# Optimization experiments

Hardware: AMD Instinct MI355X
Metric: run time of the kernel (lower is better)

The kernel has to match this reference:

```python
"""One inference step of a 4-layer hybrid causal decoder trunk (parallel gated branches).

Each layer: h = RMSNorm(x) -> one combined input projection whose columns are split among
four parallel token mixers (A: multi-scale retention, B: sliding-window GQA with attention
sinks and partial rotary, C: multi-scale causal pooling, D: HGRN2 gated linear recurrence);
each branch output is multiplied by its own SiLU gate path, projected to D_MODEL, weighted by a
per-channel sigmoid gate computed from h, summed, passed through one output projection,
RMS-normalised (sandwich post-norm) and added to the residual stream.

Inputs:
  x_prompt (BATCH, SEQ, D_MODEL), positions 0..SEQ-1, no prior state
  x_sample (DEC_BATCH, DEC_SEQ, D_MODEL), positions PAST_LEN..PAST_LEN+DEC_SEQ-1
  state_ret   (DEPTH, DEC_BATCH, H_A, DK_A, DV_A)      retention state
  cache_swa_k (DEPTH, DEC_BATCH, WINDOW, KV_B, HD_B)   last WINDOW rotated keys
  cache_swa_v (DEPTH, DEC_BATCH, WINDOW, KV_B, HD_B)   last WINDOW values
  state_pool  (DEPTH, DEC_BATCH, POOL_HIST, W_C)       last POOL_HIST pooling-branch inputs
  state_hgrn  (DEPTH, DEC_BATCH, H_D, DK_D, DV_D)      HGRN2 expanded state
  weights stacked over DEPTH (lower_bounds is the trunk-level HGRN2 lower-bound table).
Output tuple:
  (y_prompt (BATCH,SEQ,D_MODEL), y_sample (DEC_BATCH,DEC_SEQ,D_MODEL),
   ret_p (DEPTH,BATCH,H_A,DK_A,DV_A), k_p (DEPTH,BATCH,WINDOW,KV_B,HD_B),
   v_p (DEPTH,BATCH,WINDOW,KV_B,HD_B), pool_p (DEPTH,BATCH,POOL_HIST,W_C),
   hgrn_p (DEPTH,BATCH,H_D,DK_D,DV_D),
   ret_s, k_s, v_s, pool_s, hgrn_s  (same layouts with leading dims DEPTH, DEC_BATCH))
"""
import math
import jax, jax.numpy as jnp
from jax import lax
import numpy as np

D_MODEL = 1024
BATCH = 2
SEQ = 8192
DEPTH = 4
DEC_BATCH = 128
DEC_SEQ = 4
PAST_LEN = 8192

H_A = 4
DK_A = 32
DV_A = 64
RET_CHUNK = 128
RET_THETA = 10000.0
H_B = 8
KV_B = 2
G_B = H_B // KV_B
HD_B = 64
WINDOW = 128
ROPE_THETA = 500000.0
ROT_B = HD_B // 4
W_C = 256
POOL_WINDOWS = (2, 4, 8, 16)
N_POOL = 4
GC = W_C // N_POOL
POOL_HIST = 15
H_D = 4
DK_D = 64
DV_D = 64
HGRN_CHUNK = 16

W_A = H_A * DV_A
W_B = H_B * HD_B
W_D = H_D * DV_D
N_BRANCH = 4
BRANCH_WIDTHS = (W_A, W_B, W_C, W_D)
W_MIX = W_A + W_B + W_C + W_D
IN_WIDTHS = (
    H_A * DK_A, H_A * DK_A, W_A, W_A,
    H_B * HD_B, KV_B * HD_B, KV_B * HD_B, W_B,
    W_C, W_C,
    H_D * DK_D, H_D * DK_D, W_D, W_D,
    N_BRANCH * D_MODEL,
)
D_IN = sum(IN_WIDTHS)
EPS = 1e-6


def rms_norm(x, g=None):
    xf = x.astype(jnp.float32)
    y = xf * lax.rsqrt(jnp.mean(xf * xf, axis=-1, keepdims=True) + EPS)
    if g is not None:
        y = y * g.astype(jnp.float32)
    return y.astype(x.dtype)


def rope(x, pos, rot_dim, theta):
    half = rot_dim // 2
    inv = jnp.power(theta, -jnp.arange(half, dtype=jnp.float32) / half)
    ang = pos.astype(jnp.float32)[:, None] * inv[None, :]
    cos = jnp.cos(ang)[None, :, None, :]
    sin = jnp.sin(ang)[None, :, None, :]
    xf = x.astype(jnp.float32)
    x1 = xf[..., :half]
    x2 = xf[..., half:rot_dim]
    out = jnp.concatenate([x1 * cos - x2 * sin, x2 * cos + x1 * sin, xf[..., rot_dim:]], axis=-1)
    return out.astype(x.dtype)


def retention(q, k, v, s0):
    B, T, H, DK = q.shape
    DV = v.shape[-1]
    C = math.gcd(T, RET_CHUNK)
    n = T // C
    f32 = jnp.float32
    q = q.astype(f32).reshape(B, n, C, H, DK)
    k = k.astype(f32).reshape(B, n, C, H, DK)
    v = v.astype(f32).reshape(B, n, C, H, DV)
    lg = jnp.log1p(-jnp.power(2.0, -5.0 - jnp.arange(H, dtype=f32)))
    idx = jnp.arange(C, dtype=f32)
    rel = idx[:, None] - idx[None, :]
    dmask = jnp.where(rel[None] >= 0, jnp.exp(jnp.maximum(rel, 0.0)[None] * lg[:, None, None]), 0.0)
    scores = jnp.einsum('bnthd,bnshd->bnhts', q, k) * dmask[None, None]
    o = jnp.einsum('bnhts,bnshe->bnthe', scores, v)
    q_dec = q * jnp.exp((idx[:, None] + 1.0) * lg[None, :])[:, :, None]
    k_dec = k * jnp.exp((C - 1.0 - idx)[:, None] * lg[None, :])[:, :, None]
    kv = jnp.einsum('bnshd,bnshe->nbhde', k_dec, v)
    cdec = jnp.exp(C * lg)[None, :, None, None]

    def step(s, kv_n):
        return cdec * s + kv_n, s

    s_fin, s_starts = lax.scan(step, s0.astype(f32), kv)
    o = o + jnp.einsum('bnthd,nbhde->bnthe', q_dec, s_starts)
    return o.reshape(B, T, H, DV), s_fin


def hgrn2_scan(q, k, v, log_f, s0):
    B, T, H, DK = q.shape
    DV = v.shape[-1]
    C = math.gcd(T, HGRN_CHUNK)
    n = T // C
    f32 = jnp.float32
    q = q.astype(f32).reshape(B, n, C, H, DK)
    k = k.astype(f32).reshape(B, n, C, H, DK)
    v = v.astype(f32).reshape(B, n, C, H, DV)
    b = jnp.cumsum(log_f.astype(f32).reshape(B, n, C, H, DK), axis=2)
    causal = jnp.tril(jnp.ones((C, C), dtype=bool))
    diff = b[:, :, :, None] - b[:, :, None, :]
    w = jnp.exp(jnp.where(causal[None, None, :, :, None, None], diff, -jnp.inf))
    scores = jnp.einsum('bnthd,bntshd,bnshd->bnhts', q, w, k)
    o = jnp.einsum('bnhts,bnshe->bnthe', scores, v)
    b_last = b[:, :, -1]
    q_dec = q * jnp.exp(b)
    k_dec = k * jnp.exp(b_last[:, :, None] - b)
    kv = jnp.einsum('bnshd,bnshe->nbhde', k_dec, v)
    cdec = jnp.moveaxis(jnp.exp(b_last), 1, 0)[..., None]

    def step(s, xs):
        dec, kv_n = xs
        return dec * s + kv_n, s

    s_fin, s_starts = lax.scan(step, s0.astype(f32), (cdec, kv))
    o = o + jnp.einsum('bnthd,nbhde->bnthe', q_dec, s_starts)
    return o.reshape(B, T, H, DV), s_fin


def swa_sink_attention(q, k, v, k_buf, v_buf, sink, start):
    B, T = q.shape[:2]
    Bq = WINDOW if T % WINDOW == 0 else T
    nb = T // Bq
    L = WINDOW + Bq
    k_ext = jnp.concatenate([k_buf.astype(k.dtype), k], axis=1)
    v_ext = jnp.concatenate([v_buf.astype(v.dtype), v], axis=1)
    ctx = jnp.arange(nb)[:, None] * Bq + jnp.arange(L)[None, :]
    kb = k_ext[:, ctx].astype(jnp.float32)
    vb = v_ext[:, ctx].astype(jnp.float32)
    qb = q.astype(jnp.float32).reshape(B, nb, Bq, KV_B, G_B, HD_B)
    q_pos = start + jnp.arange(T).reshape(nb, Bq)
    k_pos = start - WINDOW + ctx
    dist = q_pos[:, :, None] - k_pos[:, None, :]
    mask = (dist >= 0) & (dist <= WINDOW) & (k_pos[:, None, :] >= 0)
    s = jnp.einsum('bnqkgd,bnlkd->bnkgql', qb, kb) * (HD_B ** -0.5)
    s = jnp.where(mask[None, :, None, None], s, -jnp.inf)
    sink_col = jnp.broadcast_to(sink.astype(jnp.float32).reshape(KV_B, G_B)[None, None, :, :, None, None],
                                s.shape[:-1] + (1,))
    p = jax.nn.softmax(jnp.concatenate([s, sink_col], axis=-1), axis=-1)[..., :-1]
    o = jnp.einsum('bnkgql,bnlkd->bnqkgd', p, vb)
    return o.reshape(B, T, H_B * HD_B), k_ext[:, -WINDOW:], v_ext[:, -WINDOW:]


def pool_mix(u, hist, w_pool, pool_scale, start):
    B, T, _ = u.shape
    ext_raw = jnp.concatenate([hist.astype(u.dtype), u], axis=1)
    ext = ext_raw.astype(jnp.float32)
    cs = jnp.concatenate([jnp.zeros((B, 1, W_C), jnp.float32), jnp.cumsum(ext, axis=1)], axis=1)
    end = cs[:, POOL_HIST + 1:]
    pos = start + jnp.arange(T)
    outs = []
    for g, w in enumerate(POOL_WINDOWS):
        sl = slice(g * GC, (g + 1) * GC)
        win = end[..., sl] - cs[:, POOL_HIST + 1 - w: POOL_HIST + 1 - w + T, sl]
        cnt = jnp.minimum(pos + 1, w).astype(jnp.float32)[None, :, None]
        outs.append(win / cnt)
    pooled = jnp.concatenate(outs, axis=-1) - u.astype(jnp.float32)
    mixed = jnp.einsum('btgc,gcd->btgd', pooled.reshape(B, T, N_POOL, GC),
                       w_pool.astype(jnp.float32)).reshape(B, T, W_C)
    return mixed * pool_scale.astype(jnp.float32), ext_raw[:, -POOL_HIST:]


def mixer_layer(x, start, s_ret, k_buf, v_buf, p_hist, s_hgrn, lb,
                w_in, w_branch, w_out, g_pre, g_post, sink, w_pool, pool_scale, g_hgrn):
    B, T, _ = x.shape
    dt = x.dtype
    h = rms_norm(x, g_pre)
    proj = h @ w_in
    split_idx = [int(i) for i in np.cumsum(IN_WIDTHS)[:-1]]
    (q_a, k_a, v_a, z_a, q_b, k_b, v_b, z_b, u_c, z_c,
     q_d, f_d, i_d, z_d, gl) = jnp.split(proj, split_idx, axis=-1)
    pos = start + jnp.arange(T)

    qa = rope(q_a.reshape(B, T, H_A, DK_A), pos, DK_A, RET_THETA)
    ka = rope(k_a.reshape(B, T, H_A, DK_A), pos, DK_A, RET_THETA) * (DK_A ** -0.5)
    o_a, s_ret_new = retention(qa, ka, v_a.reshape(B, T, H_A, DV_A), s_ret)
    y_a = (rms_norm(o_a).reshape(B, T, W_A) * jax.nn.silu(z_a.astype(jnp.float32))).astype(dt)

    qb = rope(q_b.reshape(B, T, H_B, HD_B), pos, ROT_B, ROPE_THETA)
    kb = rope(k_b.reshape(B, T, KV_B, HD_B), pos, ROT_B, ROPE_THETA)
    o_b, k_new, v_new = swa_sink_attention(qb, kb, v_b.reshape(B, T, KV_B, HD_B), k_buf, v_buf, sink, start)
    y_b = (o_b * jax.nn.silu(z_b.astype(jnp.float32))).astype(dt)

    o_c, p_new = pool_mix(u_c, p_hist, w_pool, pool_scale, start)
    y_c = (o_c * jax.nn.silu(z_c.astype(jnp.float32))).astype(dt)

    f = lb + (1.0 - lb) * jax.nn.sigmoid(f_d.astype(jnp.float32))
    o_d, s_hgrn_new = hgrn2_scan(jax.nn.silu(q_d.astype(jnp.float32)).reshape(B, T, H_D, DK_D),
                                 (1.0 - f).reshape(B, T, H_D, DK_D),
                                 i_d.reshape(B, T, H_D, DV_D),
                                 jnp.log(f).reshape(B, T, H_D, DK_D), s_hgrn)
    y_d = (rms_norm(o_d, g_hgrn.reshape(H_D, DV_D)).reshape(B, T, W_D)
           * jax.nn.silu(z_d.astype(jnp.float32))).astype(dt)

    gates = jax.nn.sigmoid(gl.reshape(B, T, N_BRANCH, D_MODEL))
    ys = (y_a, y_b, y_c, y_d)
    off = 0
    merged = None
    for i in range(N_BRANCH):
        wd = BRANCH_WIDTHS[i]
        term = gates[:, :, i] * (ys[i] @ w_branch[off:off + wd])
        merged = term if merged is None else merged + term
        off += wd
    out = merged @ w_out
    x_new = x + rms_norm(out, g_post)
    return (x_new, s_ret_new.astype(dt), k_new.astype(dt), v_new.astype(dt),
            p_new.astype(dt), s_hgrn_new.astype(dt))


def trunk(x, start, s_ret, k_buf, v_buf, p_hist, s_hgrn, lb,
          w_in, w_branch, w_out, g_pre, g_post, attn_sink, w_pool, pool_scale, g_hgrn):
    acc = ([], [], [], [], [])
    for l in range(DEPTH):
        x, *st = mixer_layer(x, start, s_ret[l], k_buf[l], v_buf[l], p_hist[l], s_hgrn[l], lb[l],
                             w_in[l], w_branch[l], w_out[l], g_pre[l], g_post[l], attn_sink[l],
                             w_pool[l], pool_scale[l], g_hgrn[l])
        for a, s in zip(acc, st):
            a.append(s)
    return (x, jnp.stack(acc[0]), jnp.stack(acc[1]), jnp.stack(acc[2]),
            jnp.stack(acc[3]), jnp.stack(acc[4]))


def setup_inputs(seed: int = 0) -> dict:
    key = jax.random.key(seed)
    ks = jax.random.split(key, 17)

    def nrm(k, shape, s):
        return jax.random.normal(k, shape, jnp.float32) * s

    return {
        "x_prompt": nrm(ks[0], (BATCH, SEQ, D_MODEL), 1.0),
        "x_sample": nrm(ks[1], (DEC_BATCH, DEC_SEQ, D_MODEL), 1.0),
        "state_ret": nrm(ks[2], (DEPTH, DEC_BATCH, H_A, DK_A, DV_A), 0.5),
        "cache_swa_k": nrm(ks[3], (DEPTH, DEC_BATCH, WINDOW, KV_B, HD_B), 1.0),
        "cache_swa_v": nrm(ks[4], (DEPTH, DEC_BATCH, WINDOW, KV_B, HD_B), 1.0),
        "state_pool": nrm(ks[5], (DEPTH, DEC_BATCH, POOL_HIST, W_C), 1.0),
        "state_hgrn": nrm(ks[6], (DEPTH, DEC_BATCH, H_D, DK_D, DV_D), 0.5),
        "w_in": nrm(ks[7], (DEPTH, D_MODEL, D_IN), D_MODEL ** -0.5),
        "w_branch": nrm(ks[8], (DEPTH, W_MIX, D_MODEL), (W_MIX // N_BRANCH) ** -0.5),
        "w_out": nrm(ks[9], (DEPTH, D_MODEL, D_MODEL), D_MODEL ** -0.5),
        "g_pre": 1.0 + nrm(ks[10], (DEPTH, D_MODEL), 0.1),
        "g_post": 1.0 + nrm(ks[11], (DEPTH, D_MODEL), 0.1),
        "attn_sink": nrm(ks[12], (DEPTH, H_B), 0.5),
        "w_pool": nrm(ks[13], (DEPTH, N_POOL, GC, GC), GC ** -0.5),
        "pool_scale": 1.0 + nrm(ks[14], (DEPTH, W_C), 0.1),
        "g_hgrn": 1.0 + nrm(ks[15], (DEPTH, W_D), 0.1),
        "lower_bounds": nrm(ks[16], (DEPTH, H_D * DK_D), 0.1),
    }


def reference(x_prompt, x_sample, state_ret, cache_swa_k, cache_swa_v, state_pool, state_hgrn,
              w_in, w_branch, w_out, g_pre, g_post, attn_sink, w_pool, pool_scale, g_hgrn,
              lower_bounds):
    lb = jnp.cumsum(jax.nn.softmax(lower_bounds.astype(jnp.float32), axis=0), axis=0)
    lb = lb - lb[0]
    dt = x_prompt.dtype
    y_p, r_p, k_p, v_p, pool_p, h_p = trunk(
        x_prompt, 0,
        jnp.zeros((DEPTH, BATCH, H_A, DK_A, DV_A), dt),
        jnp.zeros((DEPTH, BATCH, WINDOW, KV_B, HD_B), dt),
        jnp.zeros((DEPTH, BATCH, WINDOW, KV_B, HD_B), dt),
        jnp.zeros((DEPTH, BATCH, POOL_HIST, W_C), dt),
        jnp.zeros((DEPTH, BATCH, H_D, DK_D, DV_D), dt),
        lb, w_in, w_branch, w_out, g_pre, g_post, attn_sink, w_pool, pool_scale, g_hgrn)
    y_s, r_s, k_s, v_s, pool_s, h_s = trunk(
        x_sample, PAST_LEN, state_ret, cache_swa_k, cache_swa_v, state_pool, state_hgrn,
        lb, w_in, w_branch, w_out, g_pre, g_post, attn_sink, w_pool, pool_scale, g_hgrn)
    return (y_p, y_s, r_p, k_p, v_p, pool_p, h_p, r_s, k_s, v_s, pool_s, h_s)
```

## Files before the change

### kernel.hip

```cpp
#include <hip/hip_runtime.h>
#include <hip/hip_cooperative_groups.h>
#include <cstdio>
#include <cstdint>
#include <cmath>
namespace cg = cooperative_groups;

#define LAS __attribute__((address_space(3)))
typedef unsigned short bf16_t;
typedef short bf16x8 __attribute__((ext_vector_type(8)));
typedef float f32x4 __attribute__((ext_vector_type(4)));
typedef unsigned u32x4 __attribute__((ext_vector_type(4)));

constexpr int M_TOT = 16896, M_P = 16384, DM = 1024, DIN = 7680, NPROJ = 3584, NGATE = 4096, WMIX = 1280;
constexpr int C_QA = 0, C_KA = 128, C_VA = 256, C_ZA = 512, C_QB = 768, C_KB = 1280, C_VB = 1408, C_ZB = 1536, C_UC = 2048, C_ZC = 2304,
              C_QD = 2560, C_FD = 2816, C_ID = 3072, C_ZD = 3328;
constexpr int Y_A = 0, Y_B = 256, Y_C = 768, Y_D = 1024;
constexpr size_t O_YP = 0, O_YS = 16777216, O_RETP = 17301504, O_KP = 17367040, O_VP = 17498112, O_POOLP = 17629184, O_HGRNP = 17659904,
                 O_RETS = 17790976, O_KS = 21985280, O_VS = 30373888, O_POOLS = 38762496, O_HGRNS = 40728576, O_END = 49117184;
constexpr float EPS = 1e-6f;
constexpr int NPOS = 8196;

constexpr size_t MiB = 1u << 20;
constexpr size_t WS_ROPEA = 1 * MiB;
constexpr size_t WS_ROPEB = 3 * MiB;
constexpr size_t WS_LB = 3 * MiB + 768 * 1024;
constexpr size_t WS_WIN = 4 * MiB;
constexpr size_t WS_WB = 64 * MiB;
constexpr size_t WS_WOUT = 74 * MiB;
constexpr size_t WS_H = 82 * MiB;
constexpr size_t WS_PROJ = 115 * MiB;
constexpr size_t WS_GATES = 231 * MiB;
constexpr size_t WS_Y = 363 * MiB;
constexpr size_t WS_KVA = 405 * MiB;
constexpr size_t WS_KVD = 413 * MiB;
constexpr size_t WS_DECD = 429 * MiB;
constexpr size_t WS_END = 430 * MiB;

constexpr int LDS_BYTES = 147456;
constexpr int NTHREADS = 512;

struct Params {
    const float* x_prompt; const float* x_sample; const float* state_ret; const float* cache_k; const float* cache_v; const float* state_pool; const float* state_hgrn;
    const float* w_in; const float* w_branch; const float* w_out; const float* g_pre; const float* g_post; const float* attn_sink; const float* w_pool;
    const float* pool_scale; const float* g_hgrn; const float* lower_bounds;
    float* out; unsigned char* ws;
    double invA[16]; double invB[8];
    int ph_lo, ph_hi, coop, pad;
};

__device__ __forceinline__ float bf2f(bf16_t v) { return __uint_as_float(((unsigned)v) << 16); }
__device__ __forceinline__ bf16_t f2bf(float f) { unsigned u = __float_as_uint(f); return (bf16_t)((u + 0x7fffu + ((u >> 16) & 1u)) >> 16); }
__device__ __forceinline__ unsigned pk2(float lo, float hi) { return (unsigned)f2bf(lo) | ((unsigned)f2bf(hi) << 16); }
__device__ __forceinline__ float lo16(unsigned u) { return __uint_as_float(u << 16); }
__device__ __forceinline__ float hi16(unsigned u) { return __uint_as_float(u & 0xffff0000u); }
__device__ __forceinline__ float sigmoid_(float x) { return 1.f / (1.f + __expf(-x)); }
__device__ __forceinline__ float silu_(float x) { return x / (1.f + __expf(-x)); }
__device__ __forceinline__ float wave_sum(float v) {
    v += __shfl_xor(v, 32); v += __shfl_xor(v, 16); v += __shfl_xor(v, 8); v += __shfl_xor(v, 4); v += __shfl_xor(v, 2); v += __shfl_xor(v, 1); return v;
}
__device__ __forceinline__ float quad16_sum(float v) { v += __shfl_xor(v, 8); v += __shfl_xor(v, 4); v += __shfl_xor(v, 2); v += __shfl_xor(v, 1); return v; }
__device__ __forceinline__ float quad16_max(float v) { v = fmaxf(v, __shfl_xor(v, 8)); v = fmaxf(v, __shfl_xor(v, 4)); v = fmaxf(v, __shfl_xor(v, 2)); v = fmaxf(v, __shfl_xor(v, 1)); return v; }
__device__ __forceinline__ f32x4 mfma16(bf16x8 a, bf16x8 b, f32x4 c) { return __builtin_amdgcn_mfma_f32_16x16x32_bf16(a, b, c, 0, 0, 0); }
__device__ __forceinline__ f32x4 mma_tile(const bf16_t* As, int lda, const bf16_t* Bs, int ldb, int K, f32x4 acc, int lane) {
    const bf16_t* ap = As + (lane & 15) * lda + (lane >> 4) * 8;
    const bf16_t* bp = Bs + (lane & 15) * ldb + (lane >> 4) * 8;
    for (int k = 0; k < K; k += 32) acc = mfma16(*(const bf16x8*)(ap + k), *(const bf16x8*)(bp + k), acc);
    return acc;
}

namespace pg8 {
constexpr int BM = 256, BK = 64, HALF = 128, HTB = HALF * BK * 2, STAGE_BYTES = 8 * HTB, NXCD = 8, WGM = 8;
__host__ __device__ __forceinline__ int lds_byte(int r, int c) { const int st = (r >> 4) * 2 + (c >> 5), rr = r & 15, cc = c & 31, ob = rr * 64 + cc * 2; return st * 1024 + (ob ^ (((ob >> 9) & 1) << 5)); }
__host__ __device__ __forceinline__ void stage_rc(int b, int& R, int& C) { const int st = b / 1024, sb = b % 1024, swz = sb ^ (((sb >> 9) & 1) << 5); R = (st >> 1) * 16 + swz / 64; C = (st & 1) * 32 + (swz % 64) / 2; }
__host__ __device__ __forceinline__ int perm32(int rho) { const int n = rho >> 4, i = rho & 15; return 8 * (i >> 2) + 4 * n + (i & 3); }

struct Unit { int pm, pn, k0, nt, br; };
struct Gemm { const bf16_t* A; const bf16_t* Bt; int lda, ldb; };

struct StaticOrder {
    int nM, nN, nwg, G, c, nt;
    __device__ void init(int M, int N, int K, int G_, int c_) { nM = M / BM; nN = N / BM; nwg = nM * nN; G = G_; c = c_; nt = K / BK; }
    __device__ bool next(int i, Unit& u) const {
        const long L = (long)i * G + c; if (L >= nwg) return false;
        int wgid = (int)L; { const int q = nwg / NXCD, r = nwg % NXCD, xcd = wgid % NXCD, off = wgid / NXCD; wgid = (xcd < r ? xcd * (q + 1) : r * (q + 1) + (xcd - r) * q) + off; }
        const int nig = WGM * nN, gid = wgid / nig, fm = gid * WGM, gsz = (nM - fm) < WGM ? (nM - fm) : WGM;
        u.pm = fm + ((wgid % nig) % gsz); u.pn = (wgid % nig) / gsz; u.k0 = 0; u.nt = nt; u.br = 0; return true;
    }
};
struct TileOrder {
    int ntiles, G, c, nt;
    __device__ bool next(int i, Unit& u) const { const int t = i * G + c; if (t >= ntiles) return false; u.pm = t >> 2; u.pn = t & 3; u.k0 = 0; u.nt = nt; u.br = 0; return true; }
};
struct BranchOrder {
    int ntiles, G, c;
    __device__ bool next(int i, Unit& u) const {
        const int t = (i >> 2) * G + c; if (t >= ntiles) return false; const int br = i & 3;
        u.pm = t >> 2; u.pn = t & 3; u.br = br; u.k0 = br == 0 ? 0 : (br == 1 ? 256 : (br == 2 ? 768 : 1024)); u.nt = br == 1 ? 8 : 4; return true;
    }
};

struct EpiProj {
    static __device__ __forceinline__ bool reset(const Unit&) { return true; }
    bf16_t* proj; bf16_t* gates;
    __device__ __forceinline__ void operator()(f32x4 (&acc)[2][2][4][2], const Unit& u, int wr, int wc, int fr, int fq) const {
        const int row0 = u.pm * BM + wr * 64 + fr;
        const bool isg = u.pn >= 14;
        bf16_t* base = isg ? gates : proj; const int ld = isg ? NGATE : NPROJ;
        const int col0 = (isg ? (u.pn - 14) : u.pn) * BM + wc * 32 + 8 * fq;
#pragma unroll
        for (int ai = 0; ai < 2; ++ai)
#pragma unroll
            for (int m = 0; m < 4; ++m) { bf16_t* rowp = base + (size_t)(row0 + ai * HALF + m * 16) * ld + col0;
#pragma unroll
                for (int bj = 0; bj < 2; ++bj) { f32x4 v0 = acc[ai][bj][m][0], v1 = acc[ai][bj][m][1];
                    if (isg) {
#pragma unroll
                        for (int i = 0; i < 4; ++i) { v0[i] = fmaxf(sigmoid_(v0[i]), 1e-6f); v1[i] = fmaxf(sigmoid_(v1[i]), 1e-6f); } }
                    u32x4 w; w.x = pk2(v0[0], v0[1]); w.y = pk2(v0[2], v0[3]); w.z = pk2(v1[0], v1[1]); w.w = pk2(v1[2], v1[3]);
                    *(u32x4*)(rowp + bj * HALF) = w; } }
    }
};
struct EpiBranch {
    static __device__ __forceinline__ bool reset(const Unit& u) { return u.br == 3; }
    const bf16_t* gates; bf16_t* mb;
    __device__ __forceinline__ void operator()(f32x4 (&acc)[2][2][4][2], const Unit& u, int wr, int wc, int fr, int fq) const {
        const int row0 = u.pm * BM + wr * 64 + fr, col0 = u.pn * BM + wc * 32 + 8 * fq;
#pragma unroll
        for (int ai = 0; ai < 2; ++ai)
#pragma unroll
            for (int m = 0; m < 4; ++m) { const size_t row = (size_t)(row0 + ai * HALF + m * 16);
#pragma unroll
                for (int bj = 0; bj < 2; ++bj) { const int col = col0 + bj * HALF;
                    const u32x4 g = *(const u32x4*)(gates + row * NGATE + u.br * 1024 + col);
                    float s[8] = {lo16(g.x), hi16(g.x), lo16(g.y), hi16(g.y), lo16(g.z), hi16(g.z), lo16(g.w), hi16(g.w)};
                    if (u.br < 3) { const u32x4 gn = *(const u32x4*)(gates + row * NGATE + (u.br + 1) * 1024 + col);
                        s[0] *= __builtin_amdgcn_rcpf(lo16(gn.x)); s[1] *= __builtin_amdgcn_rcpf(hi16(gn.x)); s[2] *= __builtin_amdgcn_rcpf(lo16(gn.y)); s[3] *= __builtin_amdgcn_rcpf(hi16(gn.y));
                        s[4] *= __builtin_amdgcn_rcpf(lo16(gn.z)); s[5] *= __builtin_amdgcn_rcpf(hi16(gn.z)); s[6] *= __builtin_amdgcn_rcpf(lo16(gn.w)); s[7] *= __builtin_amdgcn_rcpf(hi16(gn.w)); }
                    f32x4 v0 = acc[ai][bj][m][0], v1 = acc[ai][bj][m][1];
                    v0[0] *= s[0]; v0[1] *= s[1]; v0[2] *= s[2]; v0[3] *= s[3]; v1[0] *= s[4]; v1[1] *= s[5]; v1[2] *= s[6]; v1[3] *= s[7];
                    if (u.br < 3) { acc[ai][bj][m][0] = v0; acc[ai][bj][m][1] = v1; }
                    else { u32x4 w; w.x = pk2(v0[0], v0[1]); w.y = pk2(v0[2], v0[3]); w.z = pk2(v1[0], v1[1]); w.w = pk2(v1[2], v1[3]); *(u32x4*)(mb + row * DM + col) = w; } } }
    }
};
struct EpiF32 {
    static __device__ __forceinline__ bool reset(const Unit&) { return true; }
    float* o;
    __device__ __forceinline__ void operator()(f32x4 (&acc)[2][2][4][2], const Unit& u, int wr, int wc, int fr, int fq) const {
        const int row0 = u.pm * BM + wr * 64 + fr, col0 = u.pn * BM + wc * 32 + 8 * fq;
#pragma unroll
        for (int ai = 0; ai < 2; ++ai)
#pragma unroll
            for (int m = 0; m < 4; ++m) { float* rowp = o + (size_t)(row0 + ai * HALF + m * 16) * DM + col0;
#pragma unroll
                for (int bj = 0; bj < 2; ++bj) { *(f32x4*)(rowp + bj * HALF) = acc[ai][bj][m][0]; *(f32x4*)(rowp + bj * HALF + 4) = acc[ai][bj][m][1]; } }
    }
};

template <class Epi, class Sched>
__device__ __forceinline__ void gemm_phase(LAS unsigned char* lds, const Gemm g, const Sched& S, const Epi& E, const int tid) {
    const int wid = __builtin_amdgcn_readfirstlane(tid >> 6), lane = tid & 63, wr = wid >> 2, wc = wid & 3, fr = lane & 15, fq = lane >> 4;
    unsigned voffA[2], voffB[2];
#pragma unroll
    for (int i = 0; i < 2; ++i) { int R, C; stage_rc(tid * 16 + i * 8192, R, C); const int Rb = (R & ~31) + perm32(R & 31);
        voffA[i] = (unsigned)(R * g.lda + C) * 2u; voffB[i] = (unsigned)(Rb * g.ldb + C) * 2u; }
    const size_t kstep = (size_t)(BK * 2);
    const size_t hstepA = (size_t)HALF * g.lda * 2, hstepB = (size_t)HALF * g.ldb * 2;
    const size_t tstepA = 2 * hstepA, tstepB = 2 * hstepB;
    const unsigned ldsw = (unsigned)wid * 1024u;
    const int aoff = lds_byte(wr * 64 + fr, fq * 8), boff = lds_byte(wc * 32 + fr, fq * 8);
#define PG8_SA(b, h) (((b) * 2 + (h)) * HTB)
#define PG8_SB(b, h) ((4 + (b) * 2 + (h)) * HTB)
#define PG8_STAGE(bufoff, gbase, voff) do { _Pragma("unroll") for (int _i = 0; _i < 2; ++_i) \
        __builtin_amdgcn_global_load_lds((const unsigned*)((const char*)(gbase) + (voff)[_i]), (LAS unsigned*)(lds + (bufoff) + ldsw + _i * 8192), 16, 0, 0); } while (0)
#define PG8_LDA(dst, b, h) do { _Pragma("unroll") for (int m = 0; m < 4; ++m) _Pragma("unroll") for (int k = 0; k < 2; ++k) dst[m][k] = *(const LAS bf16x8*)(lds + PG8_SA(b, h) + aoff + m * 2048 + k * 1024); } while (0)
#define PG8_LDB(dst, b, h) do { _Pragma("unroll") for (int n = 0; n < 2; ++n) _Pragma("unroll") for (int k = 0; k < 2; ++k) dst[n][k] = *(const LAS bf16x8*)(lds + PG8_SB(b, h) + boff + n * 2048 + k * 1024); } while (0)
#define PG8_MMA(ai, bj, At, Bt) do { __builtin_amdgcn_s_setprio(1); _Pragma("unroll") for (int m = 0; m < 4; ++m) _Pragma("unroll") for (int n = 0; n < 2; ++n) _Pragma("unroll") for (int k = 0; k < 2; ++k) \
        acc[ai][bj][m][n] = __builtin_amdgcn_mfma_f32_16x16x32_bf16(Bt[n][k], At[m][k], acc[ai][bj][m][n], 0, 0, 0); __builtin_amdgcn_s_setprio(0); } while (0)
#define PG8_WAIT_V(n) asm volatile("s_waitcnt vmcnt(" #n ")" ::: "memory")
#define PG8_WAIT_L(n) asm volatile("s_waitcnt lgkmcnt(" #n ")" ::: "memory")
#define PG8_BAR __builtin_amdgcn_s_barrier()
#define PG8_SCHED __builtin_amdgcn_sched_barrier(0)
    Unit cur, nxt; int ui = 0;
    if (!S.next(0, cur)) return;
    f32x4 acc[2][2][4][2];
#pragma unroll
    for (int a = 0; a < 2; ++a)
#pragma unroll
        for (int b = 0; b < 2; ++b)
#pragma unroll
            for (int m = 0; m < 4; ++m)
#pragma unroll
                for (int n = 0; n < 2; ++n) acc[a][b][m][n] = (f32x4){0.f, 0.f, 0.f, 0.f};
    bf16x8 At[4][2], B0[2][2], B1[2][2];
    const char* cA = (const char*)g.A + (size_t)cur.pm * tstepA + (size_t)cur.k0 * 2; const char* cB = (const char*)g.Bt + (size_t)cur.pn * tstepB + (size_t)cur.k0 * 2;
    PG8_STAGE(PG8_SB(0, 0), cB, voffB); PG8_STAGE(PG8_SB(0, 1), cB + hstepB, voffB); PG8_STAGE(PG8_SA(0, 0), cA, voffA); PG8_STAGE(PG8_SA(0, 1), cA + hstepA, voffA);
    if (wr == 1) PG8_BAR;
    PG8_WAIT_V(2); PG8_BAR;
    PG8_STAGE(PG8_SB(1, 0), cB + kstep, voffB); PG8_STAGE(PG8_SA(1, 0), cA + kstep, voffA); PG8_STAGE(PG8_SB(1, 1), cB + hstepB + kstep, voffB);
    PG8_WAIT_V(6); PG8_BAR;
    for (;;) {
        const bool has_next = S.next(ui + 1, nxt);
        const char* nA = has_next ? (const char*)g.A + (size_t)nxt.pm * tstepA + (size_t)nxt.k0 * 2 : cA;
        const char* nB = has_next ? (const char*)g.Bt + (size_t)nxt.pn * tstepB + (size_t)nxt.k0 * 2 : cB;
        const int nt = cur.nt;
        for (int t = 0; t < nt; t += 2) {
            const bool last = (t == nt - 2);
            const char* a1 = cA + (size_t)(t + 1) * kstep;
            const char* a2 = last ? nA : cA + (size_t)(t + 2) * kstep; const char* b2 = last ? nB : cB + (size_t)(t + 2) * kstep;
            const char* a3 = a2 + kstep; const char* b3 = b2 + kstep;
            PG8_LDB(B0, 0, 0); PG8_LDB(B1, 0, 1); PG8_SCHED; PG8_LDA(At, 0, 0); PG8_STAGE(PG8_SA(1, 1), a1 + hstepA, voffA);
            PG8_WAIT_V(8); PG8_WAIT_L(0); PG8_BAR; PG8_MMA(0, 0, At, B0); PG8_MMA(0, 1, At, B1); PG8_BAR; PG8_SCHED;
            PG8_LDA(At, 0, 1); PG8_STAGE(PG8_SB(0, 0), b2, voffB); PG8_STAGE(PG8_SB(0, 1), b2 + hstepB, voffB); PG8_STAGE(PG8_SA(0, 0), a2, voffA);
            PG8_WAIT_V(8); PG8_WAIT_L(0); PG8_BAR; PG8_MMA(1, 0, At, B0); PG8_MMA(1, 1, At, B1); PG8_BAR; PG8_SCHED;
            PG8_LDB(B0, 1, 0); PG8_LDB(B1, 1, 1); PG8_SCHED; PG8_LDA(At, 1, 0); PG8_STAGE(PG8_SA(0, 1), a2 + hstepA, voffA);
            PG8_WAIT_V(8); PG8_WAIT_L(0); PG8_BAR; PG8_MMA(0, 0, At, B0); PG8_MMA(0, 1, At, B1); PG8_BAR; PG8_SCHED;
            PG8_LDA(At, 1, 1); PG8_STAGE(PG8_SB(1, 0), b3, voffB); PG8_STAGE(PG8_SB(1, 1), b3 + hstepB, voffB); PG8_STAGE(PG8_SA(1, 0), a3, voffA);
            PG8_WAIT_V(8); PG8_WAIT_L(0); PG8_BAR; PG8_MMA(1, 0, At, B0); PG8_MMA(1, 1, At, B1); PG8_BAR; PG8_SCHED;
        }
        if (wr == 0) PG8_BAR;
        E(acc, cur, wr, wc, fr, fq);
        if (!has_next) break;
        if (Epi::reset(cur))
#pragma unroll
        for (int a = 0; a < 2; ++a)
#pragma unroll
            for (int b = 0; b < 2; ++b)
#pragma unroll
                for (int m = 0; m < 4; ++m)
#pragma unroll
                    for (int n = 0; n < 2; ++n) acc[a][b][m][n] = (f32x4){0.f, 0.f, 0.f, 0.f};
        cur = nxt; cA = nA; cB = nB; ++ui;
        if (wr == 1) PG8_BAR;
    }
    PG8_WAIT_V(0);
    PG8_BAR;
#undef PG8_SA
#undef PG8_SB
#undef PG8_STAGE
#undef PG8_LDA
#undef PG8_LDB
#undef PG8_MMA
#undef PG8_WAIT_V
#undef PG8_WAIT_L
#undef PG8_BAR
#undef PG8_SCHED
}
}


#define XB_TMO      128
#define XB_XCNT(j)  (256  + 64 * (j))
#define XB_XSUB(j)  (1280 + 64 * (j))
#define XB_XGEN(j)  (2304 + 64 * (j))
#define XB_TOP      3328
#define XB_TOPGEN   3392
#define XCD_BAR_WORDS 3456
#define XB_SPIN_CAP (1u << 18)
__device__ __forceinline__ unsigned xb_ld(unsigned* p)              { return __hip_atomic_load(p, __ATOMIC_RELAXED, __HIP_MEMORY_SCOPE_AGENT); }
__device__ __forceinline__ unsigned xb_add(unsigned* p, unsigned v) { return __hip_atomic_fetch_add(p, v, __ATOMIC_RELAXED, __HIP_MEMORY_SCOPE_AGENT); }
__device__ __forceinline__ unsigned xb_xcc_id() { return (unsigned)__builtin_amdgcn_s_getreg((3 << 11) | 20) & 0xFu; }
#define XB_SPIN(cond, bar) do { unsigned _sp = 0; while (cond) { __builtin_amdgcn_s_sleep(1); \
    if ((++_sp & 255u) == 0u) { if (xb_ld(&(bar)[XB_TMO])) break; if (_sp > XB_SPIN_CAP) { atomicAdd(&(bar)[XB_TMO], 1u); break; } } } } while (0)
__device__ __forceinline__ void xcd_barrier_complete(unsigned* bar, unsigned x, unsigned& nloc, unsigned& nx) {
    const unsigned G = gridDim.x * gridDim.y * gridDim.z;
    unsigned sum, cnt, mine, sp = 0u;
    for (;;) {
        sum = 0u; cnt = 0u; mine = 0u;
#pragma unroll
        for (unsigned j = 0; j < 16; ++j) { const unsigned c = xb_ld(&bar[XB_XCNT(j)]); sum += c; cnt += (c > 0u) ? 1u : 0u; mine = (j == x) ? c : mine; }
        if (sum == G) break;
        __builtin_amdgcn_s_sleep(1);
        if ((++sp & 255u) == 0u) { if (xb_ld(&bar[XB_TMO])) break; if (sp > XB_SPIN_CAP) { atomicAdd(&bar[XB_TMO], 1u); break; } }
    }
    nloc = mine > 0u ? mine : 1u; nx = cnt > 0u ? cnt : 1u;
}
__device__ __forceinline__ void xcd_barrier(unsigned* bar, volatile LAS unsigned* st) {
    asm volatile("s_waitcnt vmcnt(0)" ::: "memory");
    __syncthreads();
    if (threadIdx.x == 0) {
        const unsigned x = xb_xcc_id();
        __builtin_amdgcn_s_waitcnt(0);
        unsigned nloc = st[0], nx = st[1];
        if (nloc == 0u) { xcd_barrier_complete(bar, x, nloc, nx); st[0] = nloc; st[1] = nx; }
        const unsigned old = xb_add(&bar[XB_XSUB(x)], 1u);
        const unsigned gen = old / nloc;
        if (old + 1u == (gen + 1u) * nloc) {
            __builtin_amdgcn_fence(__ATOMIC_RELEASE, "agent");
            asm volatile("s_waitcnt vmcnt(0)" ::: "memory");
            const unsigned og = xb_add(&bar[XB_TOP], 1u);
            const unsigned tg = og / nx;
            if (og + 1u == (tg + 1u) * nx) xb_add(&bar[XB_TOPGEN], 1u);
            else XB_SPIN(xb_ld(&bar[XB_TOPGEN]) == tg, bar);
            __builtin_amdgcn_fence(__ATOMIC_ACQUIRE, "agent");
            xb_add(&bar[XB_XGEN(x)], 1u);
            asm volatile("s_waitcnt vmcnt(0)" ::: "memory");
        } else {
            XB_SPIN(xb_ld(&bar[XB_XGEN(x)]) == gen, bar);
            __builtin_amdgcn_fence(__ATOMIC_ACQUIRE, "agent");
            asm volatile("s_waitcnt vmcnt(0)" ::: "memory");
        }
    }
    __syncthreads();
}

struct Ctx {
    int bx;
    bf16_t *win, *wb, *wout, *h, *proj, *gates, *y, *mb;
    float *mf, *of, *kva, *kvd, *decd, *ropeAc, *ropeAs, *ropeBc, *ropeBs, *lbt;
    int tid, lane, w, G;
};

__device__ __forceinline__ void transpose_tile(const float* src, int N, bf16_t* dst, int Kp, int k0, int n0, float* scr, int tid) {
    const int kk = tid >> 3, c8 = (tid & 7) * 8;
    const float4* s = (const float4*)(src + (size_t)(k0 + kk) * N + n0 + c8);
    const float4 a = s[0], b = s[1];
    float* r = scr + kk * 65 + c8;
    r[0] = a.x; r[1] = a.y; r[2] = a.z; r[3] = a.w; r[4] = b.x; r[5] = b.y; r[6] = b.z; r[7] = b.w;
    __syncthreads();
    const int n = tid >> 3, k8 = (tid & 7) * 8;
    const float* q = scr + k8 * 65 + n;
    u32x4 wv; wv.x = pk2(q[0], q[65]); wv.y = pk2(q[130], q[195]); wv.z = pk2(q[260], q[325]); wv.w = pk2(q[390], q[455]);
    *(u32x4*)(dst + (size_t)(n0 + n) * Kp + k0 + k8) = wv;
    __syncthreads();
}

__device__ __forceinline__ void phase_prologue(const Params& P, Ctx& C, unsigned char* lds) {
    const int tid = C.tid;
    float* scr = (float*)lds;
    for (int job = C.bx; job < 4 * 2496; job += C.G) {
        const int l = job / 2496, j = job % 2496;
        if (j < 1920) { const int kt = j / 120, nt = j % 120; transpose_tile(P.w_in + (size_t)l * DM * DIN, DIN, C.win + (size_t)l * DIN * DM, DM, kt * 64, nt * 64, scr, tid); }
        else if (j < 2240) { const int jj = j - 1920, kt = jj / 16, nt = jj % 16; transpose_tile(P.w_branch + (size_t)l * WMIX * DM, DM, C.wb + (size_t)l * DM * WMIX, WMIX, kt * 64, nt * 64, scr, tid); }
        else { const int jj = j - 2240, kt = jj / 16, nt = jj % 16; transpose_tile(P.w_out + (size_t)l * DM * DM, DM, C.wout + (size_t)l * DM * DM, DM, kt * 64, nt * 64, scr, tid); }
    }
    for (int row = C.bx * 8 + C.w; row < M_TOT; row += C.G * 8) {
        const float* xs = row < M_P ? P.x_prompt + (size_t)row * DM : P.x_sample + (size_t)(row - M_P) * DM;
        float4 x[4]; float ss = 0.f;
#pragma unroll
        for (int i = 0; i < 4; ++i) { x[i] = ((const float4*)xs)[C.lane + 64 * i]; ss += x[i].x * x[i].x + x[i].y * x[i].y + x[i].z * x[i].z + x[i].w * x[i].w; }
        ss = wave_sum(ss); const float r = rsqrtf(ss * (1.f / DM) + EPS);
#pragma unroll
        for (int i = 0; i < 4; ++i) { ((float4*)(P.out + (size_t)row * DM))[C.lane + 64 * i] = x[i];
            const float4 g = ((const float4*)P.g_pre)[C.lane + 64 * i];
            uint2 o; o.x = pk2(x[i].x * r * g.x, x[i].y * r * g.y); o.y = pk2(x[i].z * r * g.z, x[i].w * r * g.w);
            ((uint2*)(C.h + (size_t)row * DM))[C.lane + 64 * i] = o; }
    }
    const int gt = C.bx * NTHREADS + tid, gn = C.G * NTHREADS;
    const double TWO_PI = 6.283185307179586476925286766559, INV_2PI = 0.15915494309189533576888376337251;
    for (int i = gt; i < NPOS * 24; i += gn) {
        int pos, f; double inv;
        if (i < NPOS * 16) { pos = i >> 4; f = i & 15; inv = P.invA[f]; } else { const int k = i - NPOS * 16; pos = k >> 3; f = k & 7; inv = P.invB[f]; }
        double r = (double)pos * inv * INV_2PI; r -= floor(r);
        const float a = (float)(r * TWO_PI);
        const float cs = cosf(a), sn = sinf(a);
        if (i < NPOS * 16) { C.ropeAc[i] = cs; C.ropeAs[i] = sn; } else { C.ropeBc[i - NPOS * 16] = cs; C.ropeBs[i - NPOS * 16] = sn; }
    }
    for (int c = gt; c < 256; c += gn) {
        const float v0 = P.lower_bounds[c], v1 = P.lower_bounds[256 + c], v2 = P.lower_bounds[512 + c], v3 = P.lower_bounds[768 + c];
        const float m = fmaxf(fmaxf(v0, v1), fmaxf(v2, v3));
        const float e0 = expf(v0 - m), e1 = expf(v1 - m), e2 = expf(v2 - m), e3 = expf(v3 - m), inv = 1.f / (e0 + e1 + e2 + e3);
        C.lbt[c] = 0.f; C.lbt[256 + c] = e1 * inv; C.lbt[512 + c] = (e1 + e2) * inv; C.lbt[768 + c] = (e1 + e2 + e3) * inv;
    }
}

__device__ __forceinline__ void attn_prompt_unit(const Params& P, Ctx& C, int l, int b, int qb, int kvh, unsigned char* lds) {
    const int tid = C.tid, lane = C.lane, w = C.w, fr = lane & 15, fq = lane >> 4;
    bf16_t* Ks = (bf16_t*)lds;
    bf16_t* Vt = (bf16_t*)(lds + 36864);
    bf16_t* Ps = (bf16_t*)(lds + 36864 + 35840) + w * (16 * 168);
    const int t0 = qb * 128; const size_t R0 = (size_t)b * 8192 + t0;
    const bool last = (qb == 63);
    for (int i = tid; i < 256 * 7; i += NTHREADS) {
        const int kk = i / 7, task = i - kk * 7, tk = t0 - 128 + kk;
        bf16_t* dst = Ks + kk * 72;
        if (tk < 0) { const u32x4 z = {0u, 0u, 0u, 0u}; if (task == 0) { *(u32x4*)dst = z; *(u32x4*)(dst + 8) = z; } else *(u32x4*)(dst + (task + 1) * 8) = z; }
        else {
            const bf16_t* src = C.proj + (size_t)(b * 8192 + tk) * NPROJ + C_KB + kvh * 64;
            float* kp = P.out + O_KP + ((((size_t)l * 2 + b) * 128 + (kk - 128)) * 2 + kvh) * 64;
            if (task == 0) {
                const u32x4 a = *(const u32x4*)src, bb = *(const u32x4*)(src + 8);
                const float4 c0 = *(const float4*)(C.ropeBc + tk * 8), c1 = *(const float4*)(C.ropeBc + tk * 8 + 4), s0 = *(const float4*)(C.ropeBs + tk * 8), s1 = *(const float4*)(C.ropeBs + tk * 8 + 4);
                const float x1[8] = {lo16(a.x), hi16(a.x), lo16(a.y), hi16(a.y), lo16(a.z), hi16(a.z), lo16(a.w), hi16(a.w)};
                const float x2[8] = {lo16(bb.x), hi16(bb.x), lo16(bb.y), hi16(bb.y), lo16(bb.z), hi16(bb.z), lo16(bb.w), hi16(bb.w)};
                const float cs[8] = {c0.x, c0.y, c0.z, c0.w, c1.x, c1.y, c1.z, c1.w}, sn[8] = {s0.x, s0.y, s0.z, s0.w, s1.x, s1.y, s1.z, s1.w};
                float r1[8], r2[8];
#pragma unroll
                for (int j = 0; j < 8; ++j) { r1[j] = x1[j] * cs[j] - x2[j] * sn[j]; r2[j] = x2[j] * cs[j] + x1[j] * sn[j]; }
                u32x4 o1, o2; o1.x = pk2(r1[0], r1[1]); o1.y = pk2(r1[2], r1[3]); o1.z = pk2(r1[4], r1[5]); o1.w = pk2(r1[6], r1[7]);
                o2.x = pk2(r2[0], r2[1]); o2.y = pk2(r2[2], r2[3]); o2.z = pk2(r2[4], r2[5]); o2.w = pk2(r2[6], r2[7]);
                *(u32x4*)dst = o1; *(u32x4*)(dst + 8) = o2;
                if (last && kk >= 128) {
#pragma unroll
                    for (int j = 0; j < 8; ++j) { kp[j] = r1[j]; kp[8 + j] = r2[j]; } }
            } else {
                const int c = task + 1; const u32x4 a = *(const u32x4*)(src + c * 8); *(u32x4*)(dst + c * 8) = a;
                if (last && kk >= 128) { float* o = kp + c * 8; o[0] = lo16(a.x); o[1] = hi16(a.x); o[2] = lo16(a.y); o[3] = hi16(a.y); o[4] = lo16(a.z); o[5] = hi16(a.z); o[6] = lo16(a.w); o[7] = hi16(a.w); }
            }
        }
    }
    for (int i = tid; i < 256 * 8; i += NTHREADS) {
        const int kk = i & 255, c = i >> 8, tk = t0 - 128 + kk;
        u32x4 a = {0u, 0u, 0u, 0u};
        if (tk >= 0) a = *(const u32x4*)(C.proj + (size_t)(b * 8192 + tk) * NPROJ + C_VB + kvh * 64 + c * 8);
        bf16_t* d = Vt + (c * 8) * 280 + kk;
        d[0] = (bf16_t)(a.x & 0xffff); d[280] = (bf16_t)(a.x >> 16); d[560] = (bf16_t)(a.y & 0xffff); d[840] = (bf16_t)(a.y >> 16);
        d[1120] = (bf16_t)(a.z & 0xffff); d[1400] = (bf16_t)(a.z >> 16); d[1680] = (bf16_t)(a.w & 0xffff); d[1960] = (bf16_t)(a.w >> 16);
        if (last && kk >= 128) { float* o = P.out + O_VP + ((((size_t)l * 2 + b) * 128 + (kk - 128)) * 2 + kvh) * 64 + c * 8;
            o[0] = lo16(a.x); o[1] = hi16(a.x); o[2] = lo16(a.y); o[3] = hi16(a.y); o[4] = lo16(a.z); o[5] = hi16(a.z); o[6] = lo16(a.w); o[7] = hi16(a.w); }
    }
    for (int i = tid; i < 64 * 24; i += NTHREADS) Vt[(i / 24) * 280 + 256 + (i % 24)] = 0;
    for (int i = lane; i < 16 * 16; i += 64) Ps[(i >> 4) * 168 + 144 + (i & 15)] = 0;
    __syncthreads();
    const int tq = t0 + w * 16 + fr;
    for (int g = 0; g < 4; ++g) {
        const int h = kvh * 4 + g;
        const bf16_t* qsrc = C.proj + (R0 + w * 16 + fr) * NPROJ + C_QB + h * 64;
        u32x4 q0 = *(const u32x4*)(qsrc + fq * 8); const u32x4 q1 = *(const u32x4*)(qsrc + 32 + fq * 8);
        if (fq < 2) {
            const u32x4 qp = *(const u32x4*)(qsrc + (fq ^ 1) * 8);
            const float4 c0 = *(const float4*)(C.ropeBc + tq * 8), c1 = *(const float4*)(C.ropeBc + tq * 8 + 4), s0 = *(const float4*)(C.ropeBs + tq * 8), s1 = *(const float4*)(C.ropeBs + tq * 8 + 4);
            const float sg = fq == 0 ? -1.f : 1.f;
            const float own[8] = {lo16(q0.x), hi16(q0.x), lo16(q0.y), hi16(q0.y), lo16(q0.z), hi16(q0.z), lo16(q0.w), hi16(q0.w)};
            const float par[8] = {lo16(qp.x), hi16(qp.x), lo16(qp.y), hi16(qp.y), lo16(qp.z), hi16(qp.z), lo16(qp.w), hi16(qp.w)};
            const float cs[8] = {c0.x, c0.y, c0.z, c0.w, c1.x, c1.y, c1.z, c1.w}, sn[8] = {s0.x, s0.y, s0.z, s0.w, s1.x, s1.y, s1.z, s1.w};
            float r[8];
#pragma unroll
            for (int j = 0; j < 8; ++j) r[j] = own[j] * cs[j] + sg * par[j] * sn[j];
            q0.x = pk2(r[0], r[1]); q0.y = pk2(r[2], r[3]); q0.z = pk2(r[4], r[5]); q0.w = pk2(r[6], r[7]);
        }
        const bf16x8 qa0 = __builtin_bit_cast(bf16x8, q0), qa1 = __builtin_bit_cast(bf16x8, q1);
        f32x4 S[9];
#pragma unroll
        for (int jt = 0; jt < 9; ++jt) {
            const bf16_t* kp = Ks + ((w + jt) * 16 + fr) * 72 + fq * 8;
            f32x4 a = {0.f, 0.f, 0.f, 0.f};
            a = mfma16(qa0, *(const bf16x8*)kp, a); a = mfma16(qa1, *(const bf16x8*)(kp + 32), a);
            S[jt] = a;
        }
        const float sink = P.attn_sink[l * 8 + h];
        float mx[4], sm[4];
#pragma unroll
        for (int j = 0; j < 4; ++j) {
            const int r = w * 16 + fq * 4 + j;
            float m = -1e30f;
#pragma unroll
            for (int jt = 0; jt < 9; ++jt) { const int kk = (w + jt) * 16 + fr; const bool ok = (kk >= r) && (kk <= r + 128) && (t0 - 128 + kk >= 0);
                const float s = ok ? S[jt][j] * 0.125f : -1e30f; S[jt][j] = s; m = fmaxf(m, s); }
            m = fmaxf(quad16_max(m), sink); mx[j] = m;
            float su = 0.f;
#pragma unroll
            for (int jt = 0; jt < 9; ++jt) { const float p = __expf(S[jt][j] - m); su += p; Ps[(fq * 4 + j) * 168 + jt * 16 + fr] = f2bf(p); }
            su = quad16_sum(su) + __expf(sink - m); sm[j] = 1.f / su;
        }
        __syncthreads();
        f32x4 O[4];
#pragma unroll
        for (int nt = 0; nt < 4; ++nt) O[nt] = (f32x4){0.f, 0.f, 0.f, 0.f};
#pragma unroll
        for (int kx = 0; kx < 5; ++kx) {
            const bf16x8 a = *(const bf16x8*)(Ps + fr * 168 + kx * 32 + fq * 8);
#pragma unroll
            for (int nt = 0; nt < 4; ++nt) O[nt] = mfma16(a, *(const bf16x8*)(Vt + (nt * 16 + fr) * 280 + w * 16 + kx * 32 + fq * 8), O[nt]);
        }
#pragma unroll
        for (int j = 0; j < 4; ++j) {
            const size_t row = R0 + w * 16 + fq * 4 + j;
#pragma unroll
            for (int nt = 0; nt < 4; ++nt) { const int e = nt * 16 + fr;
                const float z = bf2f(C.proj[row * NPROJ + C_ZB + h * 64 + e]);
                C.y[row * WMIX + Y_B + h * 64 + e] = f2bf(O[nt][j] * sm[j] * silu_(z)); }
        }
        __syncthreads();
    }
}

__device__ __forceinline__ void pool_prompt_unit(const Params& P, Ctx& C, int l, int tile, unsigned char* lds) {
    const int tid = C.tid, lane = C.lane, w = C.w, fr = lane & 15, fq = lane >> 4;
    bf16_t* U = (bf16_t*)lds;
    bf16_t* A = (bf16_t*)(lds + 40448);
    bf16_t* Wt = (bf16_t*)(lds + 40448 + 33792);
    const int b = tile >> 7, t0 = (tile & 127) * 64; const size_t R0 = (size_t)b * 8192 + t0;
    for (int i = tid; i < 79 * 32; i += NTHREADS) { const int r = i >> 5, c = i & 31, t = t0 - 15 + r;
        u32x4 a = {0u, 0u, 0u, 0u}; if (t >= 0) a = *(const u32x4*)(C.proj + (size_t)(b * 8192 + t) * NPROJ + C_UC + c * 8);
        *(u32x4*)(U + r * 256 + c * 8) = a; }
    for (int i = tid; i < 4 * 64 * 64; i += NTHREADS) { const int g = i >> 12, cin = (i >> 6) & 63, dout = i & 63;
        Wt[(g * 64 + dout) * 72 + cin] = f2bf(P.w_pool[(size_t)l * 16384 + i]); }
    __syncthreads();
    { const int c = tid & 255, rh = tid >> 8, g = c >> 6, wn = 2 << g;
      for (int r = rh * 32; r < rh * 32 + 32; ++r) {
          float s = 0.f; for (int j = 0; j < wn; ++j) s += bf2f(U[(r + 15 - j) * 256 + c]);
          const int pos = t0 + r; const float cnt = (float)(pos + 1 < wn ? pos + 1 : wn);
          const float u = bf2f(U[(r + 15) * 256 + c]);
          A[r * 264 + c] = f2bf(s / cnt - u);
          if (t0 == 8128 && r >= 49) P.out[O_POOLP + (((size_t)l * 2 + b) * 15 + (r - 49)) * 256 + c] = u;
      } }
    __syncthreads();
    for (int tl = w; tl < 64; tl += 8) { const int rt = tl >> 4, ct = tl & 15, g = ct >> 2;
        f32x4 acc = {0.f, 0.f, 0.f, 0.f};
        acc = mma_tile(A + rt * 16 * 264 + g * 64, 264, Wt + (g * 64 + (ct & 3) * 16) * 72, 72, 64, acc, lane);
        const int c = ct * 16 + fr; const float sc = P.pool_scale[l * 256 + c];
#pragma unroll
        for (int j = 0; j < 4; ++j) { const size_t row = R0 + rt * 16 + fq * 4 + j;
            const float z = bf2f(C.proj[row * NPROJ + C_ZC + c]);
            C.y[row * WMIX + Y_C + c] = f2bf(acc[j] * sc * silu_(z)); }
    }
    __syncthreads();
}

__device__ __forceinline__ void unpack8(const u32x4 a, float (&x)[8]) { x[0] = lo16(a.x); x[1] = hi16(a.x); x[2] = lo16(a.y); x[3] = hi16(a.y); x[4] = lo16(a.z); x[5] = hi16(a.z); x[6] = lo16(a.w); x[7] = hi16(a.w); }
__device__ __forceinline__ u32x4 pack8(const float (&x)[8]) { u32x4 w; w.x = pk2(x[0], x[1]); w.y = pk2(x[2], x[3]); w.z = pk2(x[4], x[5]); w.w = pk2(x[6], x[7]); return w; }
template <bool IS_D, bool KV>
__device__ __forceinline__ void lin_chunk(const Params& P, Ctx& C, int l, int b, int n, unsigned char* lds) {
    const int lane = C.lane, w = C.w, fr = lane & 15, fq = lane >> 4;
    constexpr int DK = IS_D ? 64 : 32, NCG = DK / 8, HPR = KV ? 4 : 2;
    constexpr int SLOT = KV ? 18432 : 53248, VP = KV ? 72 : 136;
    const size_t R0 = (size_t)b * 8192 + n * 64;
    const bf16_t* prow = C.proj + (R0 + lane) * NPROJ;
    for (int h0 = 0; h0 < 4; h0 += HPR) {
        for (int task = w; task < HPR * NCG; task += 8) {
            const int hh = task / NCG, cg = task % NCG, h = h0 + hh, d0 = cg * 8;
            unsigned char* slot = lds + hh * SLOT;
            float q[8], k[8], Bt[8], Bm[8], Bl[8];
            if (IS_D) {
                float qv[8], fv[8]; unpack8(*(const u32x4*)(prow + C_QD + h * 64 + d0), qv); unpack8(*(const u32x4*)(prow + C_FD + h * 64 + d0), fv);
                const float4 l0 = *(const float4*)(C.lbt + l * 256 + h * 64 + d0), l1 = *(const float4*)(C.lbt + l * 256 + h * 64 + d0 + 4);
                const float lb[8] = {l0.x, l0.y, l0.z, l0.w, l1.x, l1.y, l1.z, l1.w};
#pragma unroll
                for (int j = 0; j < 8; ++j) { const float f = lb[j] + (1.f - lb[j]) * sigmoid_(fv[j]); q[j] = silu_(qv[j]); k[j] = 1.f - f;
                    float v = __logf(f);
#pragma unroll
                    for (int off = 1; off < 64; off <<= 1) { const float u = __shfl_up(v, off); if (lane >= off) v += u; }
                    Bt[j] = v; Bm[j] = __shfl(v, 31); Bl[j] = __shfl(v, 63); }
                if (KV && lane == 63) {
#pragma unroll
                    for (int j = 0; j < 8; ++j) C.decd[(size_t)(b * 128 + n) * 256 + h * 64 + d0 + j] = __expf(Bl[j]); }
            } else {
                const float lg = log1pf(-exp2f(-5.f - (float)h));
                const int i0 = d0 & 15, pos = n * 64 + lane;
                float q1[8], q2[8], k1[8], k2[8];
                unpack8(*(const u32x4*)(prow + C_QA + h * 32 + i0), q1); unpack8(*(const u32x4*)(prow + C_QA + h * 32 + 16 + i0), q2);
                unpack8(*(const u32x4*)(prow + C_KA + h * 32 + i0), k1); unpack8(*(const u32x4*)(prow + C_KA + h * 32 + 16 + i0), k2);
                const float4 c0 = *(const float4*)(C.ropeAc + pos * 16 + i0), c1 = *(const float4*)(C.ropeAc + pos * 16 + i0 + 4), s0 = *(const float4*)(C.ropeAs + pos * 16 + i0), s1 = *(const float4*)(C.ropeAs + pos * 16 + i0 + 4);
                const float cs[8] = {c0.x, c0.y, c0.z, c0.w, c1.x, c1.y, c1.z, c1.w}, sn[8] = {s0.x, s0.y, s0.z, s0.w, s1.x, s1.y, s1.z, s1.w};
#pragma unroll
                for (int j = 0; j < 8; ++j) {
                    q[j] = d0 < 16 ? q1[j] * cs[j] - q2[j] * sn[j] : q2[j] * cs[j] + q1[j] * sn[j];
                    k[j] = (d0 < 16 ? k1[j] * cs[j] - k2[j] * sn[j] : k2[j] * cs[j] + k1[j] * sn[j]) * 0.17677669529663687f;
                    Bt[j] = (float)(lane + 1) * lg; Bm[j] = 32.f * lg; Bl[j] = 64.f * lg; }
            }
            if (!KV) {
                bf16_t* Qh = (bf16_t*)slot; bf16_t* Kh = (bf16_t*)(slot + 9216); bf16_t* PQ = (bf16_t*)(slot + 18432);
                float a[8], c[8], e[8];
#pragma unroll
                for (int j = 0; j < 8; ++j) { a[j] = q[j] * __expf(Bt[j] - Bm[j]); c[j] = k[j] * __expf(Bm[j] - Bt[j]); e[j] = q[j] * __expf(Bt[j]); }
                *(u32x4*)(Qh + lane * 72 + d0) = pack8(a); *(u32x4*)(Kh + lane * 72 + d0) = pack8(c); *(u32x4*)(PQ + lane * 136 + 64 + d0) = pack8(e);
            } else {
                bf16_t* KdT = (bf16_t*)slot;
#pragma unroll
                for (int j = 0; j < 8; ++j) KdT[(d0 + j) * 72 + lane] = f2bf(k[j] * __expf(Bl[j] - Bt[j]));
            }
        }
        for (int task = w; task < HPR * 8; task += 8) {
            const int hh = task >> 3, e0 = (task & 7) * 8, h = h0 + hh;
            bf16_t* VS = (bf16_t*)(lds + hh * SLOT + (KV ? 9216 : 35840));
            const u32x4 v = *(const u32x4*)(prow + (IS_D ? C_ID : C_VA) + h * 64 + e0);
            bf16_t* d = VS + e0 * VP + lane;
            d[0] = (bf16_t)(v.x & 0xffff); d[VP] = (bf16_t)(v.x >> 16); d[2 * VP] = (bf16_t)(v.y & 0xffff); d[3 * VP] = (bf16_t)(v.y >> 16);
            d[4 * VP] = (bf16_t)(v.z & 0xffff); d[5 * VP] = (bf16_t)(v.z >> 16); d[6 * VP] = (bf16_t)(v.w & 0xffff); d[7 * VP] = (bf16_t)(v.w >> 16);
            if (!KV && lane < DK) {
                const float* sp = (IS_D ? C.kvd : C.kva) + ((size_t)(b * 128 + n) * 4 + h) * (DK * 64) + lane * 64 + e0;
                const float4 s0 = *(const float4*)sp, s1 = *(const float4*)(sp + 4);
                bf16_t* ds = VS + e0 * VP + 64 + lane;
                ds[0] = f2bf(s0.x); ds[VP] = f2bf(s0.y); ds[2 * VP] = f2bf(s0.z); ds[3 * VP] = f2bf(s0.w); ds[4 * VP] = f2bf(s1.x); ds[5 * VP] = f2bf(s1.y); ds[6 * VP] = f2bf(s1.z); ds[7 * VP] = f2bf(s1.w);
            }
        }
        __syncthreads();
        if (KV) {
            constexpr int TPH = (DK / 16) * 4;
            for (int tl = w; tl < 4 * TPH; tl += 8) { const int hh = tl / TPH, r = tl % TPH, dt = r >> 2, et = r & 3, h = h0 + hh;
                const bf16_t* KdT = (const bf16_t*)(lds + hh * SLOT); const bf16_t* VT = (const bf16_t*)(lds + hh * SLOT + 9216);
                f32x4 acc = {0.f, 0.f, 0.f, 0.f};
                acc = mma_tile(KdT + dt * 16 * 72, 72, VT + et * 16 * 72, 72, 64, acc, lane);
                float* kvbase = (IS_D ? C.kvd : C.kva) + ((size_t)(b * 128 + n) * 4 + h) * (DK * 64);
#pragma unroll
                for (int j = 0; j < 4; ++j) kvbase[(dt * 16 + fq * 4 + j) * 64 + et * 16 + fr] = acc[j]; }
        } else {
            for (int tl = w; tl < 32; tl += 8) { const int hh = tl >> 4, rt = (tl >> 2) & 3, ct = tl & 3;
                const bf16_t* Qh = (const bf16_t*)(lds + hh * SLOT); const bf16_t* Kh = (const bf16_t*)(lds + hh * SLOT + 9216); bf16_t* PQ = (bf16_t*)(lds + hh * SLOT + 18432);
                f32x4 acc = {0.f, 0.f, 0.f, 0.f};
                if (ct <= rt) acc = mma_tile(Qh + rt * 16 * 72, 72, Kh + ct * 16 * 72, 72, DK, acc, lane);
#pragma unroll
                for (int j = 0; j < 4; ++j) { const int t = rt * 16 + fq * 4 + j, sidx = ct * 16 + fr; PQ[t * 136 + sidx] = f2bf(sidx <= t ? acc[j] : 0.f); } }
            __syncthreads();
            { const int hh = w >> 2, rt = w & 3, h = h0 + hh;
                const bf16_t* PQ = (const bf16_t*)(lds + hh * SLOT + 18432); const bf16_t* VS = (const bf16_t*)(lds + hh * SLOT + 35840);
                f32x4 O[4];
#pragma unroll
                for (int et = 0; et < 4; ++et) { O[et] = (f32x4){0.f, 0.f, 0.f, 0.f}; O[et] = mma_tile(PQ + rt * 16 * 136, 136, VS + et * 16 * 136, 136, 64 + DK, O[et], lane); }
#pragma unroll
                for (int j = 0; j < 4; ++j) {
                    float ss = O[0][j] * O[0][j] + O[1][j] * O[1][j] + O[2][j] * O[2][j] + O[3][j] * O[3][j];
                    ss = quad16_sum(ss); const float r = rsqrtf(ss * (1.f / 64.f) + EPS);
                    const size_t row = R0 + rt * 16 + fq * 4 + j;
#pragma unroll
                    for (int et = 0; et < 4; ++et) { const int e = et * 16 + fr;
                        const float z = bf2f(C.proj[row * NPROJ + (IS_D ? C_ZD : C_ZA) + h * 64 + e]);
                        const float gsc = IS_D ? P.g_hgrn[l * 256 + h * 64 + e] : 1.f;
                        C.y[row * WMIX + (IS_D ? Y_D : Y_A) + h * 64 + e] = f2bf(O[et][j] * r * gsc * silu_(z)); }
                }
            }
        }
        __syncthreads();
    }
}

__device__ __forceinline__ void sample_unit(const Params& P, Ctx& C, int l, int sb, unsigned char* lds) {
    const int tid = C.tid, lane = C.lane, w = C.w;
    bf16_t* prb = (bf16_t*)lds;
    float* qa = (float*)(lds + 28672);
    float* ka = qa + 512;
    float* qd = ka + 512;
    float* fd = qd + 1024;
    float* qbq = fd + 1024;
    float* kn = qbq + 2048;
    float* pl = kn + 512;
    float* ps = pl + 1024;
    float* kv = ps + 32 * 136;
    const size_t R0 = (size_t)M_P + sb * 4;
    for (int i = tid; i < 4 * 448; i += NTHREADS) { const int t = i / 448, c = i % 448;
        *(u32x4*)(prb + t * NPROJ + c * 8) = *(const u32x4*)(C.proj + (R0 + t) * NPROJ + c * 8); }
    __syncthreads();
#define PR(t, c) bf2f(prb[(t) * NPROJ + (c)])
    {
        const int t = tid >> 7, c = tid & 127, h = c >> 5, d = c & 31, ii = d & 15, pos = 8192 + t;
        const float cs = C.ropeAc[pos * 16 + ii], sn = C.ropeAs[pos * 16 + ii];
        const float q1 = PR(t, C_QA + h * 32 + ii), q2 = PR(t, C_QA + h * 32 + 16 + ii), k1 = PR(t, C_KA + h * 32 + ii), k2 = PR(t, C_KA + h * 32 + 16 + ii);
        qa[tid] = d < 16 ? q1 * cs - q2 * sn : q2 * cs + q1 * sn;
        ka[tid] = (d < 16 ? k1 * cs - k2 * sn : k2 * cs + k1 * sn) * 0.17677669529663687f;
    }
    for (int i = tid; i < 1024; i += NTHREADS) { const int t = i >> 8, c = i & 255;
        qd[i] = silu_(PR(t, C_QD + c)); const float lb = C.lbt[l * 256 + c]; fd[i] = lb + (1.f - lb) * sigmoid_(PR(t, C_FD + c));
        const int g = c >> 6, wn = 2 << g; float s = 0.f;
        for (int j = 0; j < wn; ++j) { const int e = 15 + t - j; s += e >= 15 ? PR(e - 15, C_UC + c) : P.state_pool[(((size_t)l * 128 + sb) * 15 + e) * 256 + c]; }
        pl[i] = s / (float)wn - PR(t, C_UC + c); }
    for (int i = tid; i < 2048; i += NTHREADS) { const int t = i >> 9, c = i & 511, h = c >> 6, d = c & 63; const int pos = 8192 + t;
        float v;
        if (d < 16) { const int ii = d & 7; const float cs = C.ropeBc[pos * 8 + ii], sn = C.ropeBs[pos * 8 + ii];
            const float x1 = PR(t, C_QB + h * 64 + ii), x2 = PR(t, C_QB + h * 64 + 8 + ii); v = d < 8 ? x1 * cs - x2 * sn : x2 * cs + x1 * sn; }
        else v = PR(t, C_QB + c);
        qbq[i] = v * 0.125f; }
    { const int t = tid >> 7, c = tid & 127, kh = c >> 6, d = c & 63, pos = 8192 + t;
        float v;
        if (d < 16) { const int ii = d & 7; const float cs = C.ropeBc[pos * 8 + ii], sn = C.ropeBs[pos * 8 + ii];
            const float x1 = PR(t, C_KB + kh * 64 + ii), x2 = PR(t, C_KB + kh * 64 + 8 + ii); v = d < 8 ? x1 * cs - x2 * sn : x2 * cs + x1 * sn; }
        else v = PR(t, C_KB + c);
        kn[tid] = v;
        P.out[O_KS + (((size_t)l * 128 + sb) * 128 + 124 + t) * 128 + c] = v;
        P.out[O_VS + (((size_t)l * 128 + sb) * 128 + 124 + t) * 128 + c] = PR(t, C_VB + c); }
    for (int i = tid; i < 15 * 256; i += NTHREADS) { const int r = i >> 8, c = i & 255;
        P.out[O_POOLS + (((size_t)l * 128 + sb) * 15 + r) * 256 + c] = r < 11 ? P.state_pool[(((size_t)l * 128 + sb) * 15 + r + 4) * 256 + c] : PR(r - 11, C_UC + c); }
    { const float* kc = P.cache_k + ((size_t)l * 128 + sb) * 16384; float* ko = P.out + O_KS + ((size_t)l * 128 + sb) * 16384;
      for (int i = tid; i < 4096; i += NTHREADS) { const float4 v = ((const float4*)kc)[i]; const int e = i * 4, wq = e >> 7, r = e & 127, kh = r >> 6, d = r & 63;
          float* dst = kv + (wq * 2 + kh) * 65 + d; dst[0] = v.x; dst[1] = v.y; dst[2] = v.z; dst[3] = v.w;
          if (wq >= 4) ((float4*)ko)[i - 128] = v; } }
    __syncthreads();
    if (w < 4) { const int h = w, e = lane;
        const float gam = 1.f - exp2f(-5.f - (float)h);
        const float* S0 = P.state_ret + (((size_t)l * 128 + sb) * 4 + h) * 2048; float* S1 = P.out + O_RETS + (((size_t)l * 128 + sb) * 4 + h) * 2048;
        const float v0 = PR(0, C_VA + h * 64 + e), v1 = PR(1, C_VA + h * 64 + e), v2 = PR(2, C_VA + h * 64 + e), v3 = PR(3, C_VA + h * 64 + e);
        float o0 = 0.f, o1 = 0.f, o2 = 0.f, o3 = 0.f;
#pragma unroll 8
        for (int d = 0; d < 32; ++d) { float s = S0[d * 64 + e]; const int c = h * 32 + d;
            s = gam * s + ka[c] * v0; o0 += qa[c] * s; s = gam * s + ka[128 + c] * v1; o1 += qa[128 + c] * s;
            s = gam * s + ka[256 + c] * v2; o2 += qa[256 + c] * s; s = gam * s + ka[384 + c] * v3; o3 += qa[384 + c] * s; S1[d * 64 + e] = s; }
        const float r0 = rsqrtf(wave_sum(o0 * o0) * (1.f / 64.f) + EPS), r1 = rsqrtf(wave_sum(o1 * o1) * (1.f / 64.f) + EPS);
        const float r2 = rsqrtf(wave_sum(o2 * o2) * (1.f / 64.f) + EPS), r3 = rsqrtf(wave_sum(o3 * o3) * (1.f / 64.f) + EPS);
        const int c = h * 64 + e;
        C.y[(R0 + 0) * WMIX + Y_A + c] = f2bf(o0 * r0 * silu_(PR(0, C_ZA + c))); C.y[(R0 + 1) * WMIX + Y_A + c] = f2bf(o1 * r1 * silu_(PR(1, C_ZA + c)));
        C.y[(R0 + 2) * WMIX + Y_A + c] = f2bf(o2 * r2 * silu_(PR(2, C_ZA + c))); C.y[(R0 + 3) * WMIX + Y_A + c] = f2bf(o3 * r3 * silu_(PR(3, C_ZA + c)));
    } else { const int h = w - 4, e = lane;
        const float* S0 = P.state_hgrn + (((size_t)l * 128 + sb) * 4 + h) * 4096; float* S1 = P.out + O_HGRNS + (((size_t)l * 128 + sb) * 4 + h) * 4096;
        const float v0 = PR(0, C_ID + h * 64 + e), v1 = PR(1, C_ID + h * 64 + e), v2 = PR(2, C_ID + h * 64 + e), v3 = PR(3, C_ID + h * 64 + e);
        float o0 = 0.f, o1 = 0.f, o2 = 0.f, o3 = 0.f;
#pragma unroll 8
        for (int d = 0; d < 64; ++d) { float s = S0[d * 64 + e]; const int c = h * 64 + d;
            float f = fd[c]; s = f * s + (1.f - f) * v0; o0 += qd[c] * s; f = fd[256 + c]; s = f * s + (1.f - f) * v1; o1 += qd[256 + c] * s;
            f = fd[512 + c]; s = f * s + (1.f - f) * v2; o2 += qd[512 + c] * s; f = fd[768 + c]; s = f * s + (1.f - f) * v3; o3 += qd[768 + c] * s; S1[d * 64 + e] = s; }
        const float r0 = rsqrtf(wave_sum(o0 * o0) * (1.f / 64.f) + EPS), r1 = rsqrtf(wave_sum(o1 * o1) * (1.f / 64.f) + EPS);
        const float r2 = rsqrtf(wave_sum(o2 * o2) * (1.f / 64.f) + EPS), r3 = rsqrtf(wave_sum(o3 * o3) * (1.f / 64.f) + EPS);
        const int c = h * 64 + e; const float gs = P.g_hgrn[l * 256 + c];
        C.y[(R0 + 0) * WMIX + Y_D + c] = f2bf(o0 * r0 * gs * silu_(PR(0, C_ZD + c))); C.y[(R0 + 1) * WMIX + Y_D + c] = f2bf(o1 * r1 * gs * silu_(PR(1, C_ZD + c)));
        C.y[(R0 + 2) * WMIX + Y_D + c] = f2bf(o2 * r2 * gs * silu_(PR(2, C_ZD + c))); C.y[(R0 + 3) * WMIX + Y_D + c] = f2bf(o3 * r3 * gs * silu_(PR(3, C_ZD + c)));
    }
    { const int c = tid & 255, tp = tid >> 8, g = c >> 6, dout = c & 63;
      float a0 = 0.f, a1 = 0.f; const float* wp = P.w_pool + ((size_t)l * 4 + g) * 4096 + dout;
#pragma unroll 8
      for (int cin = 0; cin < 64; ++cin) { const float wv = wp[cin * 64]; a0 += pl[(2 * tp) * 256 + g * 64 + cin] * wv; a1 += pl[(2 * tp + 1) * 256 + g * 64 + cin] * wv; }
      const float sc = P.pool_scale[l * 256 + c];
      C.y[(R0 + 2 * tp) * WMIX + Y_C + c] = f2bf(a0 * sc * silu_(PR(2 * tp, C_ZC + c)));
      C.y[(R0 + 2 * tp + 1) * WMIX + Y_C + c] = f2bf(a1 * sc * silu_(PR(2 * tp + 1, C_ZC + c))); }
    for (int i = tid; i < 4224; i += NTHREADS) { const int kh = i / 2112, rem = i - kh * 2112, r16 = rem / 132, kk = rem - r16 * 132, g = r16 >> 2, t = r16 & 3, h = kh * 4 + g;
        const bool ok = kk < 128 ? (kk >= t) : (kk - 128 <= t);
        const float* kp = kk < 128 ? kv + (kk * 2 + kh) * 65 : kn + (kk - 128) * 128 + kh * 64;
        const float* qp = qbq + t * 512 + h * 64;
        float s = 0.f;
#pragma unroll 16
        for (int d = 0; d < 64; ++d) s += qp[d] * kp[d];
        ps[(h * 4 + t) * 136 + kk] = ok ? s : -1e30f; }
    __syncthreads();
    { const int h = w; const float sink = P.attn_sink[l * 8 + h];
      for (int t = 0; t < 4; ++t) { float* pr_ = ps + (h * 4 + t) * 136;
          const float s0 = pr_[lane], s1 = pr_[lane + 64], s2 = lane < 4 ? pr_[lane + 128] : -1e30f;
          float m = fmaxf(fmaxf(s0, s1), s2); m = fmaxf(m, __shfl_xor(m, 32)); m = fmaxf(m, __shfl_xor(m, 16)); m = fmaxf(m, __shfl_xor(m, 8)); m = fmaxf(m, __shfl_xor(m, 4)); m = fmaxf(m, __shfl_xor(m, 2)); m = fmaxf(m, __shfl_xor(m, 1));
          m = fmaxf(m, sink);
          const float p0 = __expf(s0 - m), p1 = __expf(s1 - m), p2 = lane < 4 ? __expf(s2 - m) : 0.f;
          const float inv = 1.f / (wave_sum(p0 + p1 + p2) + __expf(sink - m));
          pr_[lane] = p0 * inv; pr_[lane + 64] = p1 * inv; if (lane < 4) pr_[lane + 128] = p2 * inv; } }
    __syncthreads();
    { const float* vc = P.cache_v + ((size_t)l * 128 + sb) * 16384; float* vo = P.out + O_VS + ((size_t)l * 128 + sb) * 16384;
      for (int i = tid; i < 4096; i += NTHREADS) { const float4 v = ((const float4*)vc)[i]; const int e = i * 4, wq = e >> 7, r = e & 127, kh = r >> 6, d = r & 63;
          float* dst = kv + (wq * 2 + kh) * 65 + d; dst[0] = v.x; dst[1] = v.y; dst[2] = v.z; dst[3] = v.w;
          if (wq >= 4) ((float4*)vo)[i - 128] = v; } }
    __syncthreads();
    { const int h = w, kh = h >> 2, e = lane;
      float o0 = 0.f, o1 = 0.f, o2 = 0.f, o3 = 0.f; const float* p0 = ps + (h * 4) * 136;
      for (int kk = 0; kk < 128; ++kk) { const float v = kv[(kk * 2 + kh) * 65 + e]; o0 += p0[kk] * v; o1 += p0[136 + kk] * v; o2 += p0[272 + kk] * v; o3 += p0[408 + kk] * v; }
      for (int kk = 128; kk < 132; ++kk) { const float v = PR(kk - 128, C_VB + kh * 64 + e); o0 += p0[kk] * v; o1 += p0[136 + kk] * v; o2 += p0[272 + kk] * v; o3 += p0[408 + kk] * v; }
      const int c = h * 64 + e;
      C.y[(R0 + 0) * WMIX + Y_B + c] = f2bf(o0 * silu_(PR(0, C_ZB + c))); C.y[(R0 + 1) * WMIX + Y_B + c] = f2bf(o1 * silu_(PR(1, C_ZB + c)));
      C.y[(R0 + 2) * WMIX + Y_B + c] = f2bf(o2 * silu_(PR(2, C_ZB + c))); C.y[(R0 + 3) * WMIX + Y_B + c] = f2bf(o3 * silu_(PR(3, C_ZB + c))); }
#undef PR
    __syncthreads();
}


__device__ __forceinline__ void sample_branch_tile(Ctx& C, int l, int tile) {
    const int lane = C.lane, w = C.w, fr = lane & 15, fq = lane >> 4;
    const int r0 = M_P + (tile >> 4) * 32 + (w >> 2) * 16, c0 = (tile & 15) * 64 + (w & 3) * 16;
    const bf16_t* A = C.y + (size_t)(r0 + fr) * WMIX + fq * 8;
    const bf16_t* B = C.wb + (size_t)l * DM * WMIX + (size_t)(c0 + fr) * WMIX + fq * 8;
    f32x4 acc = {0.f, 0.f, 0.f, 0.f};
#pragma unroll
    for (int br = 0; br < 4; ++br) {
        const int k0 = br == 0 ? 0 : (br == 1 ? 256 : (br == 2 ? 768 : 1024)), k1 = br == 0 ? 256 : (br == 1 ? 768 : (br == 2 ? 1024 : 1280));
#pragma unroll 8
        for (int k = k0; k < k1; k += 32) acc = mfma16(*(const bf16x8*)(A + k), *(const bf16x8*)(B + k), acc);
#pragma unroll
        for (int j = 0; j < 4; ++j) { const bf16_t* gp = C.gates + (size_t)(r0 + fq * 4 + j) * NGATE + br * 1024 + c0 + fr;
            float sc = bf2f(gp[0]); if (br < 3) sc *= __builtin_amdgcn_rcpf(bf2f(gp[1024])); acc[j] *= sc; }
    }
#pragma unroll
    for (int j = 0; j < 4; ++j) C.mb[(size_t)(r0 + fq * 4 + j) * DM + c0 + fr] = f2bf(acc[j]);
}
__device__ __forceinline__ void sample_out_tile(Ctx& C, int l, int tile) {
    const int lane = C.lane, w = C.w, fr = lane & 15, fq = lane >> 4;
    const int r0 = M_P + (tile >> 4) * 32 + (w >> 2) * 16, c0 = (tile & 15) * 64 + (w & 3) * 16;
    const bf16_t* A = C.mb + (size_t)(r0 + fr) * DM + fq * 8;
    const bf16_t* B = C.wout + (size_t)l * DM * DM + (size_t)(c0 + fr) * DM + fq * 8;
    f32x4 acc = {0.f, 0.f, 0.f, 0.f};
#pragma unroll 8
    for (int k = 0; k < DM; k += 32) acc = mfma16(*(const bf16x8*)(A + k), *(const bf16x8*)(B + k), acc);
#pragma unroll
    for (int j = 0; j < 4; ++j) C.of[(size_t)(r0 + fq * 4 + j) * DM + c0 + fr] = acc[j];
}

__device__ __forceinline__ void phase_scan(const Params& P, Ctx& C, int l) {
    for (int g = C.bx * NTHREADS + C.tid; g < 49152; g += C.G * NTHREADS) {
        if (g < 16384) { const int b = g >> 13, r = g & 8191, h = r >> 11, de = r & 2047;
            float* base = C.kva + ((size_t)(b * 128) * 4 + h) * 2048 + de;
            const float dec = __expf(64.f * log1pf(-exp2f(-5.f - (float)h)));
            float S = 0.f;
            for (int n0 = 0; n0 < 128; n0 += 16) { float v[16];
#pragma unroll
                for (int i = 0; i < 16; ++i) v[i] = base[(size_t)(n0 + i) * 8192];
#pragma unroll
                for (int i = 0; i < 16; ++i) { base[(size_t)(n0 + i) * 8192] = S; S = dec * S + v[i]; } }
            P.out[O_RETP + (((size_t)l * 2 + b) * 4 + h) * 2048 + de] = S;
        } else { const int gg = g - 16384, b = gg >> 14, r = gg & 16383, h = r >> 12, de = r & 4095, d = de >> 6;
            float* base = C.kvd + ((size_t)(b * 128) * 4 + h) * 4096 + de;
            const float* dp = C.decd + (size_t)(b * 128) * 256 + h * 64 + d;
            float S = 0.f;
            for (int n0 = 0; n0 < 128; n0 += 16) { float v[16], dc[16];
#pragma unroll
                for (int i = 0; i < 16; ++i) { v[i] = base[(size_t)(n0 + i) * 16384]; dc[i] = dp[(n0 + i) * 256]; }
#pragma unroll
                for (int i = 0; i < 16; ++i) { base[(size_t)(n0 + i) * 16384] = S; S = dc[i] * S + v[i]; } }
            P.out[O_HGRNP + (((size_t)l * 2 + b) * 4 + h) * 4096 + de] = S;
        }
    }
}

__device__ __forceinline__ void phase_finalize(const Params& P, Ctx& C, int l) {
    const int lane = C.lane;
    for (int row = C.bx * 8 + C.w; row < M_TOT; row += C.G * 8) {
        const float4* o4 = (const float4*)(C.of + (size_t)row * DM); float4* x4 = (float4*)(P.out + (size_t)row * DM);
        float4 o[4], x[4]; float ss = 0.f;
#pragma unroll
        for (int i = 0; i < 4; ++i) { o[i] = o4[lane + 64 * i]; x[i] = x4[lane + 64 * i]; ss += o[i].x * o[i].x + o[i].y * o[i].y + o[i].z * o[i].z + o[i].w * o[i].w; }
        ss = wave_sum(ss); const float r = rsqrtf(ss * (1.f / DM) + EPS);
        float s2 = 0.f;
#pragma unroll
        for (int i = 0; i < 4; ++i) { const float4 g = ((const float4*)(P.g_post + l * DM))[lane + 64 * i];
            x[i].x += o[i].x * r * g.x; x[i].y += o[i].y * r * g.y; x[i].z += o[i].z * r * g.z; x[i].w += o[i].w * r * g.w;
            x4[lane + 64 * i] = x[i]; s2 += x[i].x * x[i].x + x[i].y * x[i].y + x[i].z * x[i].z + x[i].w * x[i].w; }
        if (l < 3) { s2 = wave_sum(s2); const float r2 = rsqrtf(s2 * (1.f / DM) + EPS);
#pragma unroll
            for (int i = 0; i < 4; ++i) { const float4 g = ((const float4*)(P.g_pre + (l + 1) * DM))[lane + 64 * i];
                uint2 ov; ov.x = pk2(x[i].x * r2 * g.x, x[i].y * r2 * g.y); ov.y = pk2(x[i].z * r2 * g.z, x[i].w * r2 * g.w);
                ((uint2*)(C.h + (size_t)row * DM))[lane + 64 * i] = ov; } }
    }
}

#ifndef PH_MASK
#define PH_MASK 2047
#endif
__global__ void __launch_bounds__(NTHREADS, 2) fwd_kernel(Params P) {
    extern __shared__ __attribute__((aligned(16))) unsigned char lds[];
    LAS unsigned char* ldsl = (LAS unsigned char*)lds;
    volatile LAS unsigned* bst = (volatile LAS unsigned*)(ldsl + LDS_BYTES - 16);
    if (threadIdx.x == 0) { bst[0] = 0u; bst[1] = 0u; if (P.coop) (void)xb_add((unsigned*)P.ws + XB_XCNT(xb_xcc_id()), 1u); }
    __syncthreads();

    for (int ph = P.ph_lo; ph < P.ph_hi; ++ph) {
        int nrep = 1;
#ifdef DUP_SP
        if (ph > 0 && ((ph - 1) % 7) == DUP_SP) nrep = 2;
#endif
        for (int rep = 0; rep < nrep; ++rep) {
        if (rep) xcd_barrier((unsigned*)P.ws, bst);
        int tid_ = threadIdx.x, bx = blockIdx.x, G_ = gridDim.x; __attribute__((address_space(1))) unsigned char* wsg = (__attribute__((address_space(1))) unsigned char*)P.ws;
        asm volatile("" : "+v"(tid_)); asm volatile("" : "+s"(bx)); asm volatile("" : "+s"(G_)); asm volatile("" : "+s"(wsg));
        unsigned char* ws = (unsigned char*)wsg;
        Ctx C;
        C.win = (bf16_t*)(ws + WS_WIN); C.wb = (bf16_t*)(ws + WS_WB); C.wout = (bf16_t*)(ws + WS_WOUT); C.h = (bf16_t*)(ws + WS_H); C.mb = (bf16_t*)(ws + WS_H);
        C.proj = (bf16_t*)(ws + WS_PROJ); C.mf = (float*)(ws + WS_PROJ); C.gates = (bf16_t*)(ws + WS_GATES); C.of = (float*)(ws + WS_GATES); C.y = (bf16_t*)(ws + WS_Y);
        C.kva = (float*)(ws + WS_KVA); C.kvd = (float*)(ws + WS_KVD); C.decd = (float*)(ws + WS_DECD);
        C.ropeAc = (float*)(ws + WS_ROPEA); C.ropeAs = C.ropeAc + NPOS * 16; C.ropeBc = (float*)(ws + WS_ROPEB); C.ropeBs = C.ropeBc + NPOS * 8; C.lbt = (float*)(ws + WS_LB);
        C.bx = bx; C.tid = tid_; C.lane = tid_ & 63; C.w = __builtin_amdgcn_readfirstlane(tid_ >> 6); C.G = G_;
        const int vcu = (C.G % 8 == 0) ? (bx % 8) * (C.G / 8) + bx / 8 : bx;
        if (ph == 0) { if (PH_MASK & 1) phase_prologue(P, C, lds); }
        else {
            const int l = (ph - 1) / 7, sp = (ph - 1) % 7;
            if (sp == 0) {
              if (PH_MASK & 2) {
                pg8::Gemm g{C.h, C.win + (size_t)l * DIN * DM, DM, DM}; pg8::StaticOrder S; S.init(M_TOT, DIN, DM, C.G, bx);
                pg8::EpiProj E{C.proj, C.gates};
                pg8::gemm_phase<pg8::EpiProj, pg8::StaticOrder>(ldsl, g, S, E, C.tid); }
            } else if (sp == 1) {
                for (int u = bx; u < 1280; u += C.G) {
                    if (u < 256) { if (PH_MASK & 4) attn_prompt_unit(P, C, l, u >> 7, (u & 127) >> 1, u & 1, lds); }
                    else if (u < 512) { if (PH_MASK & 32) lin_chunk<false, true>(P, C, l, (u - 256) >> 7, (u - 256) & 127, lds); }
                    else if (u < 768) { if (PH_MASK & 32) lin_chunk<true, true>(P, C, l, (u - 512) >> 7, (u - 512) & 127, lds); }
                    else { const int v = (u - 768) & 255, second = (u - 768) >> 8;
                        if (v < 128) { if (!second) { if (PH_MASK & 8) sample_unit(P, C, l, v, lds); } }
                        else { if (PH_MASK & 16) pool_prompt_unit(P, C, l, 2 * (v - 128) + second, lds); } }
                }
            } else if (sp == 2) { if (PH_MASK & 64) phase_scan(P, C, l); }
            else if (sp == 3) {
                for (int u = bx; u < 512; u += C.G) {
                    if (u < 256) { if (PH_MASK & 128) lin_chunk<false, false>(P, C, l, u >> 7, u & 127, lds); }
                    else { if (PH_MASK & 128) lin_chunk<true, false>(P, C, l, (u - 256) >> 7, (u - 256) & 127, lds); }
                }
            } else if (sp == 4) {
              if (PH_MASK & 256) {
                for (int t = bx; t < 256; t += C.G) sample_branch_tile(C, l, t);
                pg8::Gemm g{C.y, C.wb + (size_t)l * DM * WMIX, WMIX, WMIX}; pg8::BranchOrder S{256, C.G, vcu};
                pg8::EpiBranch E{C.gates, C.mb};
                pg8::gemm_phase<pg8::EpiBranch, pg8::BranchOrder>(ldsl, g, S, E, C.tid); }
            } else if (sp == 5) {
              if (PH_MASK & 512) {
                for (int t = bx; t < 256; t += C.G) sample_out_tile(C, l, t);
                pg8::Gemm g{C.mb, C.wout + (size_t)l * DM * DM, DM, DM}; pg8::TileOrder S{256, C.G, vcu, DM / 64};
                pg8::EpiF32 E{C.of};
                pg8::gemm_phase<pg8::EpiF32, pg8::TileOrder>(ldsl, g, S, E, C.tid); }
            } else { if (PH_MASK & 1024) phase_finalize(P, C, l); }
        }
        }
        if (ph + 1 < P.ph_hi && P.coop) { if (ph == 0) cg::this_grid().sync(); else xcd_barrier((unsigned*)P.ws, bst); }
    }
}

#ifndef N_LAUNCH_MODE
#define N_LAUNCH_MODE 1
#endif
extern "C" void kernel_launch(void* const* d_in, const int* in_sizes, int n_in, void* d_out, int out_size, void* d_ws, size_t ws_size, hipStream_t stream) {
    static int grid = 0;
    if (grid == 0) {
        if (n_in != 17 || (size_t)out_size != O_END || ws_size < WS_END) { fprintf(stderr, "kernel_launch: unexpected sizes n_in %d out %d ws %zu\n", n_in, out_size, ws_size); grid = -1; return; }
        int dev = 0, cus = 0, per_cu = 0;
        hipGetDevice(&dev); hipDeviceGetAttribute(&cus, hipDeviceAttributeMultiprocessorCount, dev);
        if (hipFuncSetAttribute((const void*)fwd_kernel, hipFuncAttributeMaxDynamicSharedMemorySize, LDS_BYTES) != hipSuccess) { fprintf(stderr, "hipFuncSetAttribute failed\n"); grid = -1; return; }
        if (hipOccupancyMaxActiveBlocksPerMultiprocessor(&per_cu, (const void*)fwd_kernel, NTHREADS, LDS_BYTES) != hipSuccess || per_cu < 1) { fprintf(stderr, "occupancy query: %d\n", per_cu); per_cu = 1; }
        (void)hipGetLastError();
        grid = cus * 1;
        if (per_cu < 1) grid = -1;
    }
    if (grid < 0) return;
    Params p{};
    const float* const* in = (const float* const*)d_in;
    p.x_prompt = in[0]; p.x_sample = in[1]; p.state_ret = in[2]; p.cache_k = in[3]; p.cache_v = in[4]; p.state_pool = in[5]; p.state_hgrn = in[6];
    p.w_in = in[7]; p.w_branch = in[8]; p.w_out = in[9]; p.g_pre = in[10]; p.g_post = in[11]; p.attn_sink = in[12]; p.w_pool = in[13];
    p.pool_scale = in[14]; p.g_hgrn = in[15]; p.lower_bounds = in[16];
    p.out = (float*)d_out; p.ws = (unsigned char*)d_ws;
    for (int i = 0; i < 16; ++i) p.invA[i] = pow(10000.0, -(double)i / 16.0);
    for (int i = 0; i < 8; ++i) p.invB[i] = pow(500000.0, -(double)i / 8.0);
    const int NPH = 29;
#if N_LAUNCH_MODE == 1
    (void)hipMemsetAsync(d_ws, 0, 16384, stream);
    p.ph_lo = 0; p.ph_hi = NPH; p.coop = 1; p.pad = 0;
    void* args[] = {&p};
    hipError_t e = hipLaunchCooperativeKernel((const void*)fwd_kernel, dim3(grid), dim3(NTHREADS), args, LDS_BYTES, stream);
    if (e != hipSuccess) fprintf(stderr, "cooperative launch failed: %s (grid %d)\n", hipGetErrorString(e), grid);
#else
    for (int ph = 0; ph < NPH; ++ph) {
        p.ph_lo = ph; p.ph_hi = ph + 1; p.coop = 0; p.pad = 0;
        hipLaunchKernelGGL(fwd_kernel, dim3(grid), dim3(NTHREADS), LDS_BYTES, stream, p);
    }
#endif
}
```

Before: 3.217 ms.

## Prefetch gates, pipeline prologue transposes, split sample unit, and batch finalize rows

This bundles several independent changes. The branch and projection GEMM epilogues are specialised at compile time, and the gate loads are batched ahead of use. The weight-transpose prologue now double-buffers LDS and prefetches the next tile. The z-gate values are hoisted ahead of the MMA work in the attention, pool and linear-chunk paths. The single sample unit is split into two units, B and ADC, so they spread across more workgroups. The scan software-pipelines its loads across blocks, and finalize processes two rows per wave to expose more memory parallelism. Together these add register pressure and extra LDS for the double buffer.

```diff
diff --git a/kernel.hip b/kernel.hip
--- a/kernel.hip
+++ b/kernel.hip
@@ -102,44 +102,72 @@
 struct EpiProj {
     static __device__ __forceinline__ bool reset(const Unit&) { return true; }
     bf16_t* proj; bf16_t* gates;
-    __device__ __forceinline__ void operator()(f32x4 (&acc)[2][2][4][2], const Unit& u, int wr, int wc, int fr, int fq) const {
-        const int row0 = u.pm * BM + wr * 64 + fr;
-        const bool isg = u.pn >= 14;
-        bf16_t* base = isg ? gates : proj; const int ld = isg ? NGATE : NPROJ;
-        const int col0 = (isg ? (u.pn - 14) : u.pn) * BM + wc * 32 + 8 * fq;
+    template <bool ISG> __device__ __forceinline__ void body(f32x4 (&acc)[2][2][4][2], bf16_t* base, int ld) const {
 #pragma unroll
         for (int ai = 0; ai < 2; ++ai)
 #pragma unroll
-            for (int m = 0; m < 4; ++m) { bf16_t* rowp = base + (size_t)(row0 + ai * HALF + m * 16) * ld + col0;
+            for (int m = 0; m < 4; ++m) { bf16_t* rowp = base + (size_t)(ai * HALF + m * 16) * ld;
 #pragma unroll
                 for (int bj = 0; bj < 2; ++bj) { f32x4 v0 = acc[ai][bj][m][0], v1 = acc[ai][bj][m][1];
-                    if (isg) {
+                    if (ISG) {
 #pragma unroll
                         for (int i = 0; i < 4; ++i) { v0[i] = fmaxf(sigmoid_(v0[i]), 1e-6f); v1[i] = fmaxf(sigmoid_(v1[i]), 1e-6f); } }
                     u32x4 w; w.x = pk2(v0[0], v0[1]); w.y = pk2(v0[2], v0[3]); w.z = pk2(v1[0], v1[1]); w.w = pk2(v1[2], v1[3]);
                     *(u32x4*)(rowp + bj * HALF) = w; } }
+    }
+    __device__ __forceinline__ void operator()(f32x4 (&acc)[2][2][4][2], const Unit& u, int wr, int wc, int fr, int fq) const {
+        const int row0 = u.pm * BM + wr * 64 + fr;
+        if (u.pn >= 14) body<true>(acc, gates + (size_t)row0 * NGATE + (u.pn - 14) * BM + wc * 32 + 8 * fq, NGATE);
+        else body<false>(acc, proj + (size_t)row0 * NPROJ + u.pn * BM + wc * 32 + 8 * fq, NPROJ);
     }
 };
 struct EpiBranch {
     static __device__ __forceinline__ bool reset(const Unit& u) { return u.br == 3; }
     const bf16_t* gates; bf16_t* mb;
+    static __device__ __forceinline__ void scale8(f32x4& v0, f32x4& v1, const u32x4 g) {
+        v0[0] *= lo16(g.x); v0[1] *= hi16(g.x); v0[2] *= lo16(g.y); v0[3] *= hi16(g.y); v1[0] *= lo16(g.z); v1[1] *= hi16(g.z); v1[2] *= lo16(g.w); v1[3] *= hi16(g.w); }
+    static __device__ __forceinline__ void rscale8(f32x4& v0, f32x4& v1, const u32x4 g) {
+        v0[0] *= __builtin_amdgcn_rcpf(lo16(g.x)); v0[1] *= __builtin_amdgcn_rcpf(hi16(g.x)); v0[2] *= __builtin_amdgcn_rcpf(lo16(g.y)); v0[3] *= __builtin_amdgcn_rcpf(hi16(g.y));
+        v1[0] *= __builtin_amdgcn_rcpf(lo16(g.z)); v1[1] *= __builtin_amdgcn_rcpf(hi16(g.z)); v1[2] *= __builtin_amdgcn_rcpf(lo16(g.w)); v1[3] *= __builtin_amdgcn_rcpf(hi16(g.w)); }
     __device__ __forceinline__ void operator()(f32x4 (&acc)[2][2][4][2], const Unit& u, int wr, int wc, int fr, int fq) const {
         const int row0 = u.pm * BM + wr * 64 + fr, col0 = u.pn * BM + wc * 32 + 8 * fq;
-#pragma unroll
-        for (int ai = 0; ai < 2; ++ai)
-#pragma unroll
-            for (int m = 0; m < 4; ++m) { const size_t row = (size_t)(row0 + ai * HALF + m * 16);
-#pragma unroll
-                for (int bj = 0; bj < 2; ++bj) { const int col = col0 + bj * HALF;
-                    const u32x4 g = *(const u32x4*)(gates + row * NGATE + u.br * 1024 + col);
-                    float s[8] = {lo16(g.x), hi16(g.x), lo16(g.y), hi16(g.y), lo16(g.z), hi16(g.z), lo16(g.w), hi16(g.w)};
-                    if (u.br < 3) { const u32x4 gn = *(const u32x4*)(gates + row * NGATE + (u.br + 1) * 1024 + col);
-                        s[0] *= __builtin_amdgcn_rcpf(lo16(gn.x)); s[1] *= __builtin_amdgcn_rcpf(hi16(gn.x)); s[2] *= __builtin_amdgcn_rcpf(lo16(gn.y)); s[3] *= __builtin_amdgcn_rcpf(hi16(gn.y));
-                        s[4] *= __builtin_amdgcn_rcpf(lo16(gn.z)); s[5] *= __builtin_amdgcn_rcpf(hi16(gn.z)); s[6] *= __builtin_amdgcn_rcpf(lo16(gn.w)); s[7] *= __builtin_amdgcn_rcpf(hi16(gn.w)); }
-                    f32x4 v0 = acc[ai][bj][m][0], v1 = acc[ai][bj][m][1];
-                    v0[0] *= s[0]; v0[1] *= s[1]; v0[2] *= s[2]; v0[3] *= s[3]; v1[0] *= s[4]; v1[1] *= s[5]; v1[2] *= s[6]; v1[3] *= s[7];
-                    if (u.br < 3) { acc[ai][bj][m][0] = v0; acc[ai][bj][m][1] = v1; }
-                    else { u32x4 w; w.x = pk2(v0[0], v0[1]); w.y = pk2(v0[2], v0[3]); w.z = pk2(v1[0], v1[1]); w.w = pk2(v1[2], v1[3]); *(u32x4*)(mb + row * DM + col) = w; } } }
+        const bf16_t* gbase = gates + (size_t)row0 * NGATE + u.br * 1024 + col0;
+        if (u.br < 3) {
+#pragma unroll
+            for (int ai = 0; ai < 2; ++ai)
+#pragma unroll
+                for (int mp = 0; mp < 2; ++mp) {
+                    u32x4 g[2][2], gn[2][2];
+#pragma unroll
+                    for (int mm = 0; mm < 2; ++mm)
+#pragma unroll
+                        for (int bj = 0; bj < 2; ++bj) { const bf16_t* p = gbase + (size_t)(ai * HALF + (mp * 2 + mm) * 16) * NGATE + bj * HALF;
+                            g[mm][bj] = *(const u32x4*)p; gn[mm][bj] = *(const u32x4*)(p + 1024); }
+#pragma unroll
+                    for (int mm = 0; mm < 2; ++mm)
+#pragma unroll
+                        for (int bj = 0; bj < 2; ++bj) { const int m = mp * 2 + mm;
+                            scale8(acc[ai][bj][m][0], acc[ai][bj][m][1], g[mm][bj]); rscale8(acc[ai][bj][m][0], acc[ai][bj][m][1], gn[mm][bj]); }
+                }
+        } else {
+#pragma unroll
+            for (int ai = 0; ai < 2; ++ai)
+#pragma unroll
+                for (int mp = 0; mp < 2; ++mp) {
+                    u32x4 g[2][2];
+#pragma unroll
+                    for (int mm = 0; mm < 2; ++mm)
+#pragma unroll
+                        for (int bj = 0; bj < 2; ++bj) g[mm][bj] = *(const u32x4*)(gbase + (size_t)(ai * HALF + (mp * 2 + mm) * 16) * NGATE + bj * HALF);
+#pragma unroll
+                    for (int mm = 0; mm < 2; ++mm)
+#pragma unroll
+                        for (int bj = 0; bj < 2; ++bj) { const int m = mp * 2 + mm;
+                            f32x4 v0 = acc[ai][bj][m][0], v1 = acc[ai][bj][m][1]; scale8(v0, v1, g[mm][bj]);
+                            u32x4 w; w.x = pk2(v0[0], v0[1]); w.y = pk2(v0[2], v0[3]); w.z = pk2(v1[0], v1[1]); w.w = pk2(v1[2], v1[3]);
+                            *(u32x4*)(mb + (size_t)(row0 + ai * HALF + m * 16) * DM + col0 + bj * HALF) = w; }
+                }
+        }
     }
 };
 struct EpiF32 {
@@ -310,28 +338,34 @@
     int tid, lane, w, G;
 };
 
-__device__ __forceinline__ void transpose_tile(const float* src, int N, bf16_t* dst, int Kp, int k0, int n0, float* scr, int tid) {
-    const int kk = tid >> 3, c8 = (tid & 7) * 8;
-    const float4* s = (const float4*)(src + (size_t)(k0 + kk) * N + n0 + c8);
-    const float4 a = s[0], b = s[1];
-    float* r = scr + kk * 65 + c8;
-    r[0] = a.x; r[1] = a.y; r[2] = a.z; r[3] = a.w; r[4] = b.x; r[5] = b.y; r[6] = b.z; r[7] = b.w;
-    __syncthreads();
-    const int n = tid >> 3, k8 = (tid & 7) * 8;
-    const float* q = scr + k8 * 65 + n;
-    u32x4 wv; wv.x = pk2(q[0], q[65]); wv.y = pk2(q[130], q[195]); wv.z = pk2(q[260], q[325]); wv.w = pk2(q[390], q[455]);
-    *(u32x4*)(dst + (size_t)(n0 + n) * Kp + k0 + k8) = wv;
-    __syncthreads();
+struct TJob { const float* src; bf16_t* dst; int N, Kp; };
+__device__ __forceinline__ TJob tjob_decode(const Params& P, Ctx& C, int job) {
+    const int l = job / 2496, j = job % 2496; TJob t; int kt, nt;
+    if (j < 1920) { kt = j / 120; nt = j % 120; t.N = DIN; t.Kp = DM; t.src = P.w_in + (size_t)l * DM * DIN; t.dst = C.win + (size_t)l * DIN * DM; }
+    else if (j < 2240) { const int jj = j - 1920; kt = jj / 16; nt = jj % 16; t.N = DM; t.Kp = WMIX; t.src = P.w_branch + (size_t)l * WMIX * DM; t.dst = C.wb + (size_t)l * DM * WMIX; }
+    else { const int jj = j - 2240; kt = jj / 16; nt = jj % 16; t.N = DM; t.Kp = DM; t.src = P.w_out + (size_t)l * DM * DM; t.dst = C.wout + (size_t)l * DM * DM; }
+    t.src += (size_t)(kt * 64) * t.N + nt * 64; t.dst += (size_t)(nt * 64) * t.Kp + kt * 64; return t;
 }
 
 __device__ __forceinline__ void phase_prologue(const Params& P, Ctx& C, unsigned char* lds) {
     const int tid = C.tid;
     float* scr = (float*)lds;
-    for (int job = C.bx; job < 4 * 2496; job += C.G) {
-        const int l = job / 2496, j = job % 2496;
-        if (j < 1920) { const int kt = j / 120, nt = j % 120; transpose_tile(P.w_in + (size_t)l * DM * DIN, DIN, C.win + (size_t)l * DIN * DM, DM, kt * 64, nt * 64, scr, tid); }
-        else if (j < 2240) { const int jj = j - 1920, kt = jj / 16, nt = jj % 16; transpose_tile(P.w_branch + (size_t)l * WMIX * DM, DM, C.wb + (size_t)l * DM * WMIX, WMIX, kt * 64, nt * 64, scr, tid); }
-        else { const int jj = j - 2240, kt = jj / 16, nt = jj % 16; transpose_tile(P.w_out + (size_t)l * DM * DM, DM, C.wout + (size_t)l * DM * DM, DM, kt * 64, nt * 64, scr, tid); }
+    {
+        const int kk = tid >> 3, c8 = (tid & 7) * 8, n = tid >> 3, k8 = (tid & 7) * 8;
+        int job = C.bx, par = 0; float4 a, b; TJob cur;
+        if (job < 4 * 2496) { cur = tjob_decode(P, C, job); const float4* sp = (const float4*)(cur.src + (size_t)kk * cur.N + c8); a = sp[0]; b = sp[1]; }
+        while (job < 4 * 2496) {
+            float* r = scr + par * (64 * 65) + kk * 65 + c8;
+            r[0] = a.x; r[1] = a.y; r[2] = a.z; r[3] = a.w; r[4] = b.x; r[5] = b.y; r[6] = b.z; r[7] = b.w;
+            const int nxt = job + C.G; TJob nj;
+            if (nxt < 4 * 2496) { nj = tjob_decode(P, C, nxt); const float4* sp = (const float4*)(nj.src + (size_t)kk * nj.N + c8); a = sp[0]; b = sp[1]; }
+            __syncthreads();
+            const float* q = scr + par * (64 * 65) + k8 * 65 + n;
+            u32x4 wv; wv.x = pk2(q[0], q[65]); wv.y = pk2(q[130], q[195]); wv.z = pk2(q[260], q[325]); wv.w = pk2(q[390], q[455]);
+            *(u32x4*)(cur.dst + (size_t)n * cur.Kp + k8) = wv;
+            cur = nj; job = nxt; par ^= 1;
+        }
+        __syncthreads();
     }
     for (int row = C.bx * 8 + C.w; row < M_TOT; row += C.G * 8) {
         const float* xs = row < M_P ? P.x_prompt + (size_t)row * DM : P.x_sample + (size_t)(row - M_P) * DM;
@@ -453,6 +487,11 @@
             su = quad16_sum(su) + __expf(sink - m); sm[j] = 1.f / su;
         }
         __syncthreads();
+        float zz[4][4];
+#pragma unroll
+        for (int j = 0; j < 4; ++j)
+#pragma unroll
+            for (int nt = 0; nt < 4; ++nt) zz[j][nt] = bf2f(C.proj[(R0 + w * 16 + fq * 4 + j) * NPROJ + C_ZB + h * 64 + nt * 16 + fr]);
         f32x4 O[4];
 #pragma unroll
         for (int nt = 0; nt < 4; ++nt) O[nt] = (f32x4){0.f, 0.f, 0.f, 0.f};
@@ -467,8 +506,7 @@
             const size_t row = R0 + w * 16 + fq * 4 + j;
 #pragma unroll
             for (int nt = 0; nt < 4; ++nt) { const int e = nt * 16 + fr;
-                const float z = bf2f(C.proj[row * NPROJ + C_ZB + h * 64 + e]);
-                C.y[row * WMIX + Y_B + h * 64 + e] = f2bf(O[nt][j] * sm[j] * silu_(z)); }
+                C.y[row * WMIX + Y_B + h * 64 + e] = f2bf(O[nt][j] * sm[j] * silu_(zz[j][nt])); }
         }
         __syncthreads();
     }
@@ -499,10 +537,12 @@
         f32x4 acc = {0.f, 0.f, 0.f, 0.f};
         acc = mma_tile(A + rt * 16 * 264 + g * 64, 264, Wt + (g * 64 + (ct & 3) * 16) * 72, 72, 64, acc, lane);
         const int c = ct * 16 + fr; const float sc = P.pool_scale[l * 256 + c];
+        float zz[4];
+#pragma unroll
+        for (int j = 0; j < 4; ++j) zz[j] = bf2f(C.proj[(R0 + rt * 16 + fq * 4 + j) * NPROJ + C_ZC + c]);
 #pragma unroll
         for (int j = 0; j < 4; ++j) { const size_t row = R0 + rt * 16 + fq * 4 + j;
-            const float z = bf2f(C.proj[row * NPROJ + C_ZC + c]);
-            C.y[row * WMIX + Y_C + c] = f2bf(acc[j] * sc * silu_(z)); }
+            C.y[row * WMIX + Y_C + c] = f2bf(acc[j] * sc * silu_(zz[j])); }
     }
     __syncthreads();
 }
@@ -594,6 +634,11 @@
             __syncthreads();
             { const int hh = w >> 2, rt = w & 3, h = h0 + hh;
                 const bf16_t* PQ = (const bf16_t*)(lds + hh * SLOT + 18432); const bf16_t* VS = (const bf16_t*)(lds + hh * SLOT + 35840);
+                float zz[4][4], gg[4];
+#pragma unroll
+                for (int et = 0; et < 4; ++et) { gg[et] = IS_D ? P.g_hgrn[l * 256 + h * 64 + et * 16 + fr] : 1.f;
+#pragma unroll
+                    for (int j = 0; j < 4; ++j) zz[j][et] = bf2f(C.proj[(R0 + rt * 16 + fq * 4 + j) * NPROJ + (IS_D ? C_ZD : C_ZA) + h * 64 + et * 16 + fr]); }
                 f32x4 O[4];
 #pragma unroll
                 for (int et = 0; et < 4; ++et) { O[et] = (f32x4){0.f, 0.f, 0.f, 0.f}; O[et] = mma_tile(PQ + rt * 16 * 136, 136, VS + et * 16 * 136, 136, 64 + DK, O[et], lane); }
@@ -604,9 +649,7 @@
                     const size_t row = R0 + rt * 16 + fq * 4 + j;
 #pragma unroll
                     for (int et = 0; et < 4; ++et) { const int e = et * 16 + fr;
-                        const float z = bf2f(C.proj[row * NPROJ + (IS_D ? C_ZD : C_ZA) + h * 64 + e]);
-                        const float gsc = IS_D ? P.g_hgrn[l * 256 + h * 64 + e] : 1.f;
-                        C.y[row * WMIX + (IS_D ? Y_D : Y_A) + h * 64 + e] = f2bf(O[et][j] * r * gsc * silu_(z)); }
+                        C.y[row * WMIX + (IS_D ? Y_D : Y_A) + h * 64 + e] = f2bf(O[et][j] * r * gg[et] * silu_(zz[j][et])); }
                 }
             }
         }
@@ -614,35 +657,25 @@
     }
 }
 
-__device__ __forceinline__ void sample_unit(const Params& P, Ctx& C, int l, int sb, unsigned char* lds) {
+#define PR(t, c) bf2f(prb[(t) * NPROJ + (c)])
+__device__ __forceinline__ void sample_b_unit(const Params& P, Ctx& C, int l, int sb, unsigned char* lds) {
     const int tid = C.tid, lane = C.lane, w = C.w;
     bf16_t* prb = (bf16_t*)lds;
-    float* qa = (float*)(lds + 28672);
-    float* ka = qa + 512;
-    float* qd = ka + 512;
-    float* fd = qd + 1024;
-    float* qbq = fd + 1024;
+    float* qbq = (float*)(lds + 28672);
     float* kn = qbq + 2048;
-    float* pl = kn + 512;
-    float* ps = pl + 1024;
+    float* ps = kn + 512;
     float* kv = ps + 32 * 136;
     const size_t R0 = (size_t)M_P + sb * 4;
+    const float4* kc4 = (const float4*)(P.cache_k + ((size_t)l * 128 + sb) * 16384);
+    const float4* vc4 = (const float4*)(P.cache_v + ((size_t)l * 128 + sb) * 16384);
     for (int i = tid; i < 4 * 448; i += NTHREADS) { const int t = i / 448, c = i % 448;
         *(u32x4*)(prb + t * NPROJ + c * 8) = *(const u32x4*)(C.proj + (R0 + t) * NPROJ + c * 8); }
-    __syncthreads();
-#define PR(t, c) bf2f(prb[(t) * NPROJ + (c)])
-    {
-        const int t = tid >> 7, c = tid & 127, h = c >> 5, d = c & 31, ii = d & 15, pos = 8192 + t;
-        const float cs = C.ropeAc[pos * 16 + ii], sn = C.ropeAs[pos * 16 + ii];
-        const float q1 = PR(t, C_QA + h * 32 + ii), q2 = PR(t, C_QA + h * 32 + 16 + ii), k1 = PR(t, C_KA + h * 32 + ii), k2 = PR(t, C_KA + h * 32 + 16 + ii);
-        qa[tid] = d < 16 ? q1 * cs - q2 * sn : q2 * cs + q1 * sn;
-        ka[tid] = (d < 16 ? k1 * cs - k2 * sn : k2 * cs + k1 * sn) * 0.17677669529663687f;
-    }
-    for (int i = tid; i < 1024; i += NTHREADS) { const int t = i >> 8, c = i & 255;
-        qd[i] = silu_(PR(t, C_QD + c)); const float lb = C.lbt[l * 256 + c]; fd[i] = lb + (1.f - lb) * sigmoid_(PR(t, C_FD + c));
-        const int g = c >> 6, wn = 2 << g; float s = 0.f;
-        for (int j = 0; j < wn; ++j) { const int e = 15 + t - j; s += e >= 15 ? PR(e - 15, C_UC + c) : P.state_pool[(((size_t)l * 128 + sb) * 15 + e) * 256 + c]; }
-        pl[i] = s / (float)wn - PR(t, C_UC + c); }
+    { float4* ko = (float4*)(P.out + O_KS + ((size_t)l * 128 + sb) * 16384);
+#pragma unroll
+      for (int j = 0; j < 8; ++j) { const int i = tid + NTHREADS * j, e = i * 4, wq = e >> 7, r = e & 127; const float4 v = kc4[i];
+          *(float4*)(kv + (wq * 2 + (r >> 6)) * 68 + (r & 63)) = v;
+          if (wq >= 4) ko[i - 128] = v; } }
+    __syncthreads();
     for (int i = tid; i < 2048; i += NTHREADS) { const int t = i >> 9, c = i & 511, h = c >> 6, d = c & 63; const int pos = 8192 + t;
         float v;
         if (d < 16) { const int ii = d & 7; const float cs = C.ropeBc[pos * 8 + ii], sn = C.ropeBs[pos * 8 + ii];
@@ -657,57 +690,21 @@
         kn[tid] = v;
         P.out[O_KS + (((size_t)l * 128 + sb) * 128 + 124 + t) * 128 + c] = v;
         P.out[O_VS + (((size_t)l * 128 + sb) * 128 + 124 + t) * 128 + c] = PR(t, C_VB + c); }
-    for (int i = tid; i < 15 * 256; i += NTHREADS) { const int r = i >> 8, c = i & 255;
-        P.out[O_POOLS + (((size_t)l * 128 + sb) * 15 + r) * 256 + c] = r < 11 ? P.state_pool[(((size_t)l * 128 + sb) * 15 + r + 4) * 256 + c] : PR(r - 11, C_UC + c); }
-    { const float* kc = P.cache_k + ((size_t)l * 128 + sb) * 16384; float* ko = P.out + O_KS + ((size_t)l * 128 + sb) * 16384;
-      for (int i = tid; i < 4096; i += NTHREADS) { const float4 v = ((const float4*)kc)[i]; const int e = i * 4, wq = e >> 7, r = e & 127, kh = r >> 6, d = r & 63;
-          float* dst = kv + (wq * 2 + kh) * 65 + d; dst[0] = v.x; dst[1] = v.y; dst[2] = v.z; dst[3] = v.w;
-          if (wq >= 4) ((float4*)ko)[i - 128] = v; } }
-    __syncthreads();
-    if (w < 4) { const int h = w, e = lane;
-        const float gam = 1.f - exp2f(-5.f - (float)h);
-        const float* S0 = P.state_ret + (((size_t)l * 128 + sb) * 4 + h) * 2048; float* S1 = P.out + O_RETS + (((size_t)l * 128 + sb) * 4 + h) * 2048;
-        const float v0 = PR(0, C_VA + h * 64 + e), v1 = PR(1, C_VA + h * 64 + e), v2 = PR(2, C_VA + h * 64 + e), v3 = PR(3, C_VA + h * 64 + e);
-        float o0 = 0.f, o1 = 0.f, o2 = 0.f, o3 = 0.f;
-#pragma unroll 8
-        for (int d = 0; d < 32; ++d) { float s = S0[d * 64 + e]; const int c = h * 32 + d;
-            s = gam * s + ka[c] * v0; o0 += qa[c] * s; s = gam * s + ka[128 + c] * v1; o1 += qa[128 + c] * s;
-            s = gam * s + ka[256 + c] * v2; o2 += qa[256 + c] * s; s = gam * s + ka[384 + c] * v3; o3 += qa[384 + c] * s; S1[d * 64 + e] = s; }
-        const float r0 = rsqrtf(wave_sum(o0 * o0) * (1.f / 64.f) + EPS), r1 = rsqrtf(wave_sum(o1 * o1) * (1.f / 64.f) + EPS);
-        const float r2 = rsqrtf(wave_sum(o2 * o2) * (1.f / 64.f) + EPS), r3 = rsqrtf(wave_sum(o3 * o3) * (1.f / 64.f) + EPS);
-        const int c = h * 64 + e;
-        C.y[(R0 + 0) * WMIX + Y_A + c] = f2bf(o0 * r0 * silu_(PR(0, C_ZA + c))); C.y[(R0 + 1) * WMIX + Y_A + c] = f2bf(o1 * r1 * silu_(PR(1, C_ZA + c)));
-        C.y[(R0 + 2) * WMIX + Y_A + c] = f2bf(o2 * r2 * silu_(PR(2, C_ZA + c))); C.y[(R0 + 3) * WMIX + Y_A + c] = f2bf(o3 * r3 * silu_(PR(3, C_ZA + c)));
-    } else { const int h = w - 4, e = lane;
-        const float* S0 = P.state_hgrn + (((size_t)l * 128 + sb) * 4 + h) * 4096; float* S1 = P.out + O_HGRNS + (((size_t)l * 128 + sb) * 4 + h) * 4096;
-        const float v0 = PR(0, C_ID + h * 64 + e), v1 = PR(1, C_ID + h * 64 + e), v2 = PR(2, C_ID + h * 64 + e), v3 = PR(3, C_ID + h * 64 + e);
-        float o0 = 0.f, o1 = 0.f, o2 = 0.f, o3 = 0.f;
-#pragma unroll 8
-        for (int d = 0; d < 64; ++d) { float s = S0[d * 64 + e]; const int c = h * 64 + d;
-            float f = fd[c]; s = f * s + (1.f - f) * v0; o0 += qd[c] * s; f = fd[256 + c]; s = f * s + (1.f - f) * v1; o1 += qd[256 + c] * s;
-            f = fd[512 + c]; s = f * s + (1.f - f) * v2; o2 += qd[512 + c] * s; f = fd[768 + c]; s = f * s + (1.f - f) * v3; o3 += qd[768 + c] * s; S1[d * 64 + e] = s; }
-        const float r0 = rsqrtf(wave_sum(o0 * o0) * (1.f / 64.f) + EPS), r1 = rsqrtf(wave_sum(o1 * o1) * (1.f / 64.f) + EPS);
-        const float r2 = rsqrtf(wave_sum(o2 * o2) * (1.f / 64.f) + EPS), r3 = rsqrtf(wave_sum(o3 * o3) * (1.f / 64.f) + EPS);
-        const int c = h * 64 + e; const float gs = P.g_hgrn[l * 256 + c];
-        C.y[(R0 + 0) * WMIX + Y_D + c] = f2bf(o0 * r0 * gs * silu_(PR(0, C_ZD + c))); C.y[(R0 + 1) * WMIX + Y_D + c] = f2bf(o1 * r1 * gs * silu_(PR(1, C_ZD + c)));
-        C.y[(R0 + 2) * WMIX + Y_D + c] = f2bf(o2 * r2 * gs * silu_(PR(2, C_ZD + c))); C.y[(R0 + 3) * WMIX + Y_D + c] = f2bf(o3 * r3 * gs * silu_(PR(3, C_ZD + c)));
-    }
-    { const int c = tid & 255, tp = tid >> 8, g = c >> 6, dout = c & 63;
-      float a0 = 0.f, a1 = 0.f; const float* wp = P.w_pool + ((size_t)l * 4 + g) * 4096 + dout;
-#pragma unroll 8
-      for (int cin = 0; cin < 64; ++cin) { const float wv = wp[cin * 64]; a0 += pl[(2 * tp) * 256 + g * 64 + cin] * wv; a1 += pl[(2 * tp + 1) * 256 + g * 64 + cin] * wv; }
-      const float sc = P.pool_scale[l * 256 + c];
-      C.y[(R0 + 2 * tp) * WMIX + Y_C + c] = f2bf(a0 * sc * silu_(PR(2 * tp, C_ZC + c)));
-      C.y[(R0 + 2 * tp + 1) * WMIX + Y_C + c] = f2bf(a1 * sc * silu_(PR(2 * tp + 1, C_ZC + c))); }
+    __syncthreads();
     for (int i = tid; i < 4224; i += NTHREADS) { const int kh = i / 2112, rem = i - kh * 2112, r16 = rem / 132, kk = rem - r16 * 132, g = r16 >> 2, t = r16 & 3, h = kh * 4 + g;
         const bool ok = kk < 128 ? (kk >= t) : (kk - 128 <= t);
-        const float* kp = kk < 128 ? kv + (kk * 2 + kh) * 65 : kn + (kk - 128) * 128 + kh * 64;
-        const float* qp = qbq + t * 512 + h * 64;
+        const float4* kp = (const float4*)(kk < 128 ? kv + (kk * 2 + kh) * 68 : kn + (kk - 128) * 128 + kh * 64);
+        const float4* qp = (const float4*)(qbq + t * 512 + h * 64);
         float s = 0.f;
-#pragma unroll 16
-        for (int d = 0; d < 64; ++d) s += qp[d] * kp[d];
+#pragma unroll 4
+        for (int d = 0; d < 16; ++d) { const float4 a = qp[d], bq = kp[d]; s += a.x * bq.x + a.y * bq.y + a.z * bq.z + a.w * bq.w; }
         ps[(h * 4 + t) * 136 + kk] = ok ? s : -1e30f; }
     __syncthreads();
+    { float4* vo = (float4*)(P.out + O_VS + ((size_t)l * 128 + sb) * 16384);
+#pragma unroll
+      for (int j = 0; j < 8; ++j) { const int i = tid + NTHREADS * j, e = i * 4, wq = e >> 7, r = e & 127; const float4 v = vc4[i];
+          *(float4*)(kv + (wq * 2 + (r >> 6)) * 68 + (r & 63)) = v;
+          if (wq >= 4) vo[i - 128] = v; } }
     { const int h = w; const float sink = P.attn_sink[l * 8 + h];
       for (int t = 0; t < 4; ++t) { float* pr_ = ps + (h * 4 + t) * 136;
           const float s0 = pr_[lane], s1 = pr_[lane + 64], s2 = lane < 4 ? pr_[lane + 128] : -1e30f;
@@ -717,22 +714,95 @@
           const float inv = 1.f / (wave_sum(p0 + p1 + p2) + __expf(sink - m));
           pr_[lane] = p0 * inv; pr_[lane + 64] = p1 * inv; if (lane < 4) pr_[lane + 128] = p2 * inv; } }
     __syncthreads();
-    { const float* vc = P.cache_v + ((size_t)l * 128 + sb) * 16384; float* vo = P.out + O_VS + ((size_t)l * 128 + sb) * 16384;
-      for (int i = tid; i < 4096; i += NTHREADS) { const float4 v = ((const float4*)vc)[i]; const int e = i * 4, wq = e >> 7, r = e & 127, kh = r >> 6, d = r & 63;
-          float* dst = kv + (wq * 2 + kh) * 65 + d; dst[0] = v.x; dst[1] = v.y; dst[2] = v.z; dst[3] = v.w;
-          if (wq >= 4) ((float4*)vo)[i - 128] = v; } }
-    __syncthreads();
     { const int h = w, kh = h >> 2, e = lane;
       float o0 = 0.f, o1 = 0.f, o2 = 0.f, o3 = 0.f; const float* p0 = ps + (h * 4) * 136;
-      for (int kk = 0; kk < 128; ++kk) { const float v = kv[(kk * 2 + kh) * 65 + e]; o0 += p0[kk] * v; o1 += p0[136 + kk] * v; o2 += p0[272 + kk] * v; o3 += p0[408 + kk] * v; }
+#pragma unroll 8
+      for (int kk = 0; kk < 128; ++kk) { const float v = kv[(kk * 2 + kh) * 68 + e]; o0 += p0[kk] * v; o1 += p0[136 + kk] * v; o2 += p0[272 + kk] * v; o3 += p0[408 + kk] * v; }
+#pragma unroll
       for (int kk = 128; kk < 132; ++kk) { const float v = PR(kk - 128, C_VB + kh * 64 + e); o0 += p0[kk] * v; o1 += p0[136 + kk] * v; o2 += p0[272 + kk] * v; o3 += p0[408 + kk] * v; }
       const int c = h * 64 + e;
       C.y[(R0 + 0) * WMIX + Y_B + c] = f2bf(o0 * silu_(PR(0, C_ZB + c))); C.y[(R0 + 1) * WMIX + Y_B + c] = f2bf(o1 * silu_(PR(1, C_ZB + c)));
       C.y[(R0 + 2) * WMIX + Y_B + c] = f2bf(o2 * silu_(PR(2, C_ZB + c))); C.y[(R0 + 3) * WMIX + Y_B + c] = f2bf(o3 * silu_(PR(3, C_ZB + c))); }
+    __syncthreads();
+}
+
+__device__ __forceinline__ void sample_adc_unit(const Params& P, Ctx& C, int l, int sb, unsigned char* lds) {
+    const int tid = C.tid, lane = C.lane, w = C.w;
+    bf16_t* prb = (bf16_t*)lds;
+    float* qa = (float*)(lds + 28672);
+    float* ka = qa + 512;
+    float* qd = ka + 512;
+    float* fd = qd + 1024;
+    float* pl = fd + 1024;
+    float* part = pl + 1024;
+    const size_t R0 = (size_t)M_P + sb * 4;
+    const int h = w >> 1, half = w & 1, e = lane;
+    const float* SD0 = P.state_hgrn + (((size_t)l * 128 + sb) * 4 + h) * 4096 + (half * 32) * 64 + e;
+    const float* SA0 = P.state_ret + (((size_t)l * 128 + sb) * 4 + h) * 2048 + (half * 16) * 64 + e;
+    float sd[32], sa[16];
+#pragma unroll
+    for (int i = 0; i < 32; ++i) sd[i] = SD0[i * 64];
+#pragma unroll
+    for (int i = 0; i < 16; ++i) sa[i] = SA0[i * 64];
+    for (int i = tid; i < 4 * 448; i += NTHREADS) { const int t = i / 448, c = i % 448;
+        *(u32x4*)(prb + t * NPROJ + c * 8) = *(const u32x4*)(C.proj + (R0 + t) * NPROJ + c * 8); }
+    __syncthreads();
+    { const int t = tid >> 7, c = tid & 127, hh = c >> 5, d = c & 31, ii = d & 15, pos = 8192 + t;
+        const float cs = C.ropeAc[pos * 16 + ii], sn = C.ropeAs[pos * 16 + ii];
+        const float q1 = PR(t, C_QA + hh * 32 + ii), q2 = PR(t, C_QA + hh * 32 + 16 + ii), k1 = PR(t, C_KA + hh * 32 + ii), k2 = PR(t, C_KA + hh * 32 + 16 + ii);
+        qa[tid] = d < 16 ? q1 * cs - q2 * sn : q2 * cs + q1 * sn;
+        ka[tid] = (d < 16 ? k1 * cs - k2 * sn : k2 * cs + k1 * sn) * 0.17677669529663687f; }
+    for (int i = tid; i < 1024; i += NTHREADS) { const int t = i >> 8, c = i & 255;
+        qd[i] = silu_(PR(t, C_QD + c)); const float lb = C.lbt[l * 256 + c]; fd[i] = lb + (1.f - lb) * sigmoid_(PR(t, C_FD + c));
+        const int g = c >> 6, wn = 2 << g; float s = 0.f;
+        for (int j = 0; j < wn; ++j) { const int ee = 15 + t - j; s += ee >= 15 ? PR(ee - 15, C_UC + c) : P.state_pool[(((size_t)l * 128 + sb) * 15 + ee) * 256 + c]; }
+        pl[i] = s / (float)wn - PR(t, C_UC + c); }
+    for (int i = tid; i < 15 * 256; i += NTHREADS) { const int r = i >> 8, c = i & 255;
+        P.out[O_POOLS + (((size_t)l * 128 + sb) * 15 + r) * 256 + c] = r < 11 ? P.state_pool[(((size_t)l * 128 + sb) * 15 + r + 4) * 256 + c] : PR(r - 11, C_UC + c); }
+    const int pc = tid & 255, tp = tid >> 8, pg = pc >> 6;
+    const float* wp = P.w_pool + ((size_t)l * 4 + pg) * 4096 + (pc & 63);
+    __syncthreads();
+    {
+        float* S1 = P.out + O_HGRNS + (((size_t)l * 128 + sb) * 4 + h) * 4096 + (half * 32) * 64 + e;
+        const float v0 = PR(0, C_ID + h * 64 + e), v1 = PR(1, C_ID + h * 64 + e), v2 = PR(2, C_ID + h * 64 + e), v3 = PR(3, C_ID + h * 64 + e);
+        float o0 = 0.f, o1 = 0.f, o2 = 0.f, o3 = 0.f;
+#pragma unroll
+        for (int i = 0; i < 32; ++i) { float s = sd[i]; const int c = h * 64 + half * 32 + i;
+            float f = fd[c]; s = f * s + (1.f - f) * v0; o0 += qd[c] * s; f = fd[256 + c]; s = f * s + (1.f - f) * v1; o1 += qd[256 + c] * s;
+            f = fd[512 + c]; s = f * s + (1.f - f) * v2; o2 += qd[512 + c] * s; f = fd[768 + c]; s = f * s + (1.f - f) * v3; o3 += qd[768 + c] * s; S1[i * 64] = s; __builtin_amdgcn_sched_barrier(0); }
+        float* pp = part + (w * 2 + 1) * 256 + e; pp[0] = o0; pp[64] = o1; pp[128] = o2; pp[192] = o3;
+    }
+    {
+        const float gam = 1.f - exp2f(-5.f - (float)h);
+        float* S1 = P.out + O_RETS + (((size_t)l * 128 + sb) * 4 + h) * 2048 + (half * 16) * 64 + e;
+        const float v0 = PR(0, C_VA + h * 64 + e), v1 = PR(1, C_VA + h * 64 + e), v2 = PR(2, C_VA + h * 64 + e), v3 = PR(3, C_VA + h * 64 + e);
+        float o0 = 0.f, o1 = 0.f, o2 = 0.f, o3 = 0.f;
+#pragma unroll
+        for (int i = 0; i < 16; ++i) { float s = sa[i]; const int c = h * 32 + half * 16 + i;
+            s = gam * s + ka[c] * v0; o0 += qa[c] * s; s = gam * s + ka[128 + c] * v1; o1 += qa[128 + c] * s;
+            s = gam * s + ka[256 + c] * v2; o2 += qa[256 + c] * s; s = gam * s + ka[384 + c] * v3; o3 += qa[384 + c] * s; S1[i * 64] = s; __builtin_amdgcn_sched_barrier(0); }
+        float* pp = part + (w * 2) * 256 + e; pp[0] = o0; pp[64] = o1; pp[128] = o2; pp[192] = o3;
+    }
+    { float a0 = 0.f, a1 = 0.f;
+      for (int c0 = 0; c0 < 64; c0 += 16) { float wv[16];
+#pragma unroll
+          for (int i = 0; i < 16; ++i) wv[i] = wp[(c0 + i) * 64];
+#pragma unroll
+          for (int i = 0; i < 16; ++i) { a0 += pl[(2 * tp) * 256 + pg * 64 + c0 + i] * wv[i]; a1 += pl[(2 * tp + 1) * 256 + pg * 64 + c0 + i] * wv[i]; } }
+      const float sc = P.pool_scale[l * 256 + pc];
+      C.y[(R0 + 2 * tp) * WMIX + Y_C + pc] = f2bf(a0 * sc * silu_(PR(2 * tp, C_ZC + pc)));
+      C.y[(R0 + 2 * tp + 1) * WMIX + Y_C + pc] = f2bf(a1 * sc * silu_(PR(2 * tp + 1, C_ZC + pc))); }
+    __syncthreads();
+    { const bool isd = w >= 4; const int hh = w & 3, c = hh * 64 + e;
+      const float* p0 = part + ((2 * hh) * 2 + (isd ? 1 : 0)) * 256 + e; const float* p1 = p0 + 512;
+      const float gs = isd ? P.g_hgrn[l * 256 + c] : 1.f; const int zc = isd ? C_ZD : C_ZA, yc = isd ? Y_D : Y_A;
+#pragma unroll
+      for (int t = 0; t < 4; ++t) { const float o = p0[t * 64] + p1[t * 64];
+          const float r = rsqrtf(wave_sum(o * o) * (1.f / 64.f) + EPS);
+          C.y[(R0 + t) * WMIX + yc + c] = f2bf(o * r * gs * silu_(PR(t, zc + c))); } }
+    __syncthreads();
+}
 #undef PR
-    __syncthreads();
-}
-
 
 __device__ __forceinline__ void sample_branch_tile(Ctx& C, int l, int tile) {
     const int lane = C.lane, w = C.w, fr = lane & 15, fq = lane >> 4;
@@ -740,14 +810,18 @@
     const bf16_t* A = C.y + (size_t)(r0 + fr) * WMIX + fq * 8;
     const bf16_t* B = C.wb + (size_t)l * DM * WMIX + (size_t)(c0 + fr) * WMIX + fq * 8;
     f32x4 acc = {0.f, 0.f, 0.f, 0.f};
+    float gv[4][4];
+#pragma unroll
+    for (int br = 0; br < 4; ++br)
+#pragma unroll
+        for (int j = 0; j < 4; ++j) gv[br][j] = bf2f(C.gates[(size_t)(r0 + fq * 4 + j) * NGATE + br * 1024 + c0 + fr]);
 #pragma unroll
     for (int br = 0; br < 4; ++br) {
         const int k0 = br == 0 ? 0 : (br == 1 ? 256 : (br == 2 ? 768 : 1024)), k1 = br == 0 ? 256 : (br == 1 ? 768 : (br == 2 ? 1024 : 1280));
 #pragma unroll 8
         for (int k = k0; k < k1; k += 32) acc = mfma16(*(const bf16x8*)(A + k), *(const bf16x8*)(B + k), acc);
 #pragma unroll
-        for (int j = 0; j < 4; ++j) { const bf16_t* gp = C.gates + (size_t)(r0 + fq * 4 + j) * NGATE + br * 1024 + c0 + fr;
-            float sc = bf2f(gp[0]); if (br < 3) sc *= __builtin_amdgcn_rcpf(bf2f(gp[1024])); acc[j] *= sc; }
+        for (int j = 0; j < 4; ++j) { float sc = gv[br][j]; if (br < 3) sc *= __builtin_amdgcn_rcpf(gv[br + 1][j]); acc[j] *= sc; }
     }
 #pragma unroll
     for (int j = 0; j < 4; ++j) C.mb[(size_t)(r0 + fq * 4 + j) * DM + c0 + fr] = f2bf(acc[j]);
@@ -766,48 +840,59 @@
 
 __device__ __forceinline__ void phase_scan(const Params& P, Ctx& C, int l) {
     for (int g = C.bx * NTHREADS + C.tid; g < 49152; g += C.G * NTHREADS) {
-        if (g < 16384) { const int b = g >> 13, r = g & 8191, h = r >> 11, de = r & 2047;
-            float* base = C.kva + ((size_t)(b * 128) * 4 + h) * 2048 + de;
-            const float dec = __expf(64.f * log1pf(-exp2f(-5.f - (float)h)));
-            float S = 0.f;
-            for (int n0 = 0; n0 < 128; n0 += 16) { float v[16];
-#pragma unroll
-                for (int i = 0; i < 16; ++i) v[i] = base[(size_t)(n0 + i) * 8192];
-#pragma unroll
-                for (int i = 0; i < 16; ++i) { base[(size_t)(n0 + i) * 8192] = S; S = dec * S + v[i]; } }
-            P.out[O_RETP + (((size_t)l * 2 + b) * 4 + h) * 2048 + de] = S;
-        } else { const int gg = g - 16384, b = gg >> 14, r = gg & 16383, h = r >> 12, de = r & 4095, d = de >> 6;
-            float* base = C.kvd + ((size_t)(b * 128) * 4 + h) * 4096 + de;
-            const float* dp = C.decd + (size_t)(b * 128) * 256 + h * 64 + d;
-            float S = 0.f;
-            for (int n0 = 0; n0 < 128; n0 += 16) { float v[16], dc[16];
-#pragma unroll
-                for (int i = 0; i < 16; ++i) { v[i] = base[(size_t)(n0 + i) * 16384]; dc[i] = dp[(n0 + i) * 256]; }
-#pragma unroll
-                for (int i = 0; i < 16; ++i) { base[(size_t)(n0 + i) * 16384] = S; S = dc[i] * S + v[i]; } }
-            P.out[O_HGRNP + (((size_t)l * 2 + b) * 4 + h) * 4096 + de] = S;
-        }
+        const bool isA = g < 16384;
+        const int gg = isA ? g : g - 16384;
+        const int b = isA ? (gg >> 13) : (gg >> 14), r = isA ? (gg & 8191) : (gg & 16383), h = isA ? (r >> 11) : (r >> 12), de = isA ? (r & 2047) : (r & 4095);
+        float* base = isA ? C.kva + ((size_t)(b * 128) * 4 + h) * 2048 + de : C.kvd + ((size_t)(b * 128) * 4 + h) * 4096 + de;
+        const size_t stride = isA ? 8192 : 16384;
+        const float* dp = C.decd + (size_t)(b * 128) * 256 + h * 64 + (de >> 6);
+        const float decA = __expf(64.f * log1pf(-exp2f(-5.f - (float)h)));
+        const float* lp = base; float* sp = base; const float* dlp = dp;
+        float S = 0.f, va[16], da[16];
+#pragma unroll
+        for (int i = 0; i < 16; ++i) { va[i] = *lp; lp += stride; da[i] = isA ? decA : *dlp; dlp += 256; }
+        for (int blk = 0; blk < 8; ++blk) {
+            float vb[16], db[16];
+            if (blk < 7) {
+#pragma unroll
+                for (int i = 0; i < 16; ++i) { vb[i] = *lp; lp += stride; db[i] = isA ? decA : *dlp; dlp += 256; } }
+#pragma unroll
+            for (int i = 0; i < 16; ++i) { *sp = S; sp += stride; S = da[i] * S + va[i]; }
+#pragma unroll
+            for (int i = 0; i < 16; ++i) { va[i] = vb[i]; da[i] = db[i]; }
+        }
+        float* fin = isA ? P.out + O_RETP + (((size_t)l * 2 + b) * 4 + h) * 2048 + de : P.out + O_HGRNP + (((size_t)l * 2 + b) * 4 + h) * 4096 + de;
+        *fin = S;
     }
 }
 
 __device__ __forceinline__ void phase_finalize(const Params& P, Ctx& C, int l) {
-    const int lane = C.lane;
-    for (int row = C.bx * 8 + C.w; row < M_TOT; row += C.G * 8) {
-        const float4* o4 = (const float4*)(C.of + (size_t)row * DM); float4* x4 = (float4*)(P.out + (size_t)row * DM);
-        float4 o[4], x[4]; float ss = 0.f;
-#pragma unroll
-        for (int i = 0; i < 4; ++i) { o[i] = o4[lane + 64 * i]; x[i] = x4[lane + 64 * i]; ss += o[i].x * o[i].x + o[i].y * o[i].y + o[i].z * o[i].z + o[i].w * o[i].w; }
-        ss = wave_sum(ss); const float r = rsqrtf(ss * (1.f / DM) + EPS);
-        float s2 = 0.f;
+    const int lane = C.lane; const int stride = C.G * 8;
+    for (int row0 = C.bx * 8 + C.w; row0 < M_TOT; row0 += 2 * stride) {
+        const int row1 = row0 + stride; const bool has1 = row1 < M_TOT; const int r1 = has1 ? row1 : row0;
+        const float4* oA = (const float4*)(C.of + (size_t)row0 * DM); float4* xA = (float4*)(P.out + (size_t)row0 * DM);
+        const float4* oB = (const float4*)(C.of + (size_t)r1 * DM); float4* xB = (float4*)(P.out + (size_t)r1 * DM);
+        float4 o0[4], x0[4], o1[4], x1[4]; float ss0 = 0.f, ss1 = 0.f;
+#pragma unroll
+        for (int i = 0; i < 4; ++i) { o0[i] = oA[lane + 64 * i]; x0[i] = xA[lane + 64 * i]; o1[i] = oB[lane + 64 * i]; x1[i] = xB[lane + 64 * i]; }
+#pragma unroll
+        for (int i = 0; i < 4; ++i) { ss0 += o0[i].x * o0[i].x + o0[i].y * o0[i].y + o0[i].z * o0[i].z + o0[i].w * o0[i].w; ss1 += o1[i].x * o1[i].x + o1[i].y * o1[i].y + o1[i].z * o1[i].z + o1[i].w * o1[i].w; }
+        ss0 = wave_sum(ss0); ss1 = wave_sum(ss1);
+        const float ra = rsqrtf(ss0 * (1.f / DM) + EPS), rb = rsqrtf(ss1 * (1.f / DM) + EPS);
+        float s0 = 0.f, s1 = 0.f;
 #pragma unroll
         for (int i = 0; i < 4; ++i) { const float4 g = ((const float4*)(P.g_post + l * DM))[lane + 64 * i];
-            x[i].x += o[i].x * r * g.x; x[i].y += o[i].y * r * g.y; x[i].z += o[i].z * r * g.z; x[i].w += o[i].w * r * g.w;
-            x4[lane + 64 * i] = x[i]; s2 += x[i].x * x[i].x + x[i].y * x[i].y + x[i].z * x[i].z + x[i].w * x[i].w; }
-        if (l < 3) { s2 = wave_sum(s2); const float r2 = rsqrtf(s2 * (1.f / DM) + EPS);
+            x0[i].x += o0[i].x * ra * g.x; x0[i].y += o0[i].y * ra * g.y; x0[i].z += o0[i].z * ra * g.z; x0[i].w += o0[i].w * ra * g.w;
+            x1[i].x += o1[i].x * rb * g.x; x1[i].y += o1[i].y * rb * g.y; x1[i].z += o1[i].z * rb * g.z; x1[i].w += o1[i].w * rb * g.w;
+            xA[lane + 64 * i] = x0[i]; if (has1) xB[lane + 64 * i] = x1[i];
+            s0 += x0[i].x * x0[i].x + x0[i].y * x0[i].y + x0[i].z * x0[i].z + x0[i].w * x0[i].w; s1 += x1[i].x * x1[i].x + x1[i].y * x1[i].y + x1[i].z * x1[i].z + x1[i].w * x1[i].w; }
+        if (l < 3) { s0 = wave_sum(s0); s1 = wave_sum(s1); const float qa = rsqrtf(s0 * (1.f / DM) + EPS), qb = rsqrtf(s1 * (1.f / DM) + EPS);
 #pragma unroll
             for (int i = 0; i < 4; ++i) { const float4 g = ((const float4*)(P.g_pre + (l + 1) * DM))[lane + 64 * i];
-                uint2 ov; ov.x = pk2(x[i].x * r2 * g.x, x[i].y * r2 * g.y); ov.y = pk2(x[i].z * r2 * g.z, x[i].w * r2 * g.w);
-                ((uint2*)(C.h + (size_t)row * DM))[lane + 64 * i] = ov; } }
+                uint2 ov; ov.x = pk2(x0[i].x * qa * g.x, x0[i].y * qa * g.y); ov.y = pk2(x0[i].z * qa * g.z, x0[i].w * qa * g.w);
+                ((uint2*)(C.h + (size_t)row0 * DM))[lane + 64 * i] = ov;
+                if (has1) { uint2 ow; ow.x = pk2(x1[i].x * qb * g.x, x1[i].y * qb * g.y); ow.y = pk2(x1[i].z * qb * g.z, x1[i].w * qb * g.w);
+                    ((uint2*)(C.h + (size_t)row1 * DM))[lane + 64 * i] = ow; } } }
     }
 }
 
@@ -825,6 +910,7 @@
         int nrep = 1;
 #ifdef DUP_SP
         if (ph > 0 && ((ph - 1) % 7) == DUP_SP) nrep = 2;
+        if (ph == 0 && DUP_SP == 7) nrep = 5;
 #endif
         for (int rep = 0; rep < nrep; ++rep) {
         if (rep) xcd_barrier((unsigned*)P.ws, bst);
@@ -848,16 +934,17 @@
                 pg8::gemm_phase<pg8::EpiProj, pg8::StaticOrder>(ldsl, g, S, E, C.tid); }
             } else if (sp == 1) {
                 for (int u = bx; u < 1280; u += C.G) {
+                    asm volatile("" : "+v"(C.tid)); C.lane = C.tid & 63; C.w = __builtin_amdgcn_readfirstlane(C.tid >> 6);
                     if (u < 256) { if (PH_MASK & 4) attn_prompt_unit(P, C, l, u >> 7, (u & 127) >> 1, u & 1, lds); }
                     else if (u < 512) { if (PH_MASK & 32) lin_chunk<false, true>(P, C, l, (u - 256) >> 7, (u - 256) & 127, lds); }
                     else if (u < 768) { if (PH_MASK & 32) lin_chunk<true, true>(P, C, l, (u - 512) >> 7, (u - 512) & 127, lds); }
-                    else { const int v = (u - 768) & 255, second = (u - 768) >> 8;
-                        if (v < 128) { if (!second) { if (PH_MASK & 8) sample_unit(P, C, l, v, lds); } }
-                        else { if (PH_MASK & 16) pool_prompt_unit(P, C, l, 2 * (v - 128) + second, lds); } }
+                    else if (u < 1024) { const int v = u - 768; if (PH_MASK & 8) { if (v < 128) { if (!(PH_MASK & 4096)) sample_b_unit(P, C, l, v, lds); } else { if (!(PH_MASK & 8192)) sample_adc_unit(P, C, l, v - 128, lds); } } }
+                    else { if (PH_MASK & 16) pool_prompt_unit(P, C, l, u - 1024, lds); }
                 }
             } else if (sp == 2) { if (PH_MASK & 64) phase_scan(P, C, l); }
             else if (sp == 3) {
                 for (int u = bx; u < 512; u += C.G) {
+                    asm volatile("" : "+v"(C.tid)); C.lane = C.tid & 63; C.w = __builtin_amdgcn_readfirstlane(C.tid >> 6);
                     if (u < 256) { if (PH_MASK & 128) lin_chunk<false, false>(P, C, l, u >> 7, u & 127, lds); }
                     else { if (PH_MASK & 128) lin_chunk<true, false>(P, C, l, (u - 256) >> 7, (u - 256) & 127, lds); }
                 }
```

Measured after the change: 2.991 ms. 7.0% less time.
